# Performance work log

Hardware: AMD Instinct MI355X
Metric: run time of the kernel (lower is better)

Reference implementation:

```python
"""Hybrid streaming encoder trunk: one inference step for first-chunk and later-chunk requests.

Each of DEPTH layers: x += W_out [GLA group ; Diff-attention group](RMSNorm(x)), then x += SwiGLU(RMSNorm(x)); final RMSNorm.
One combined input projection per layer feeds both head groups (parallel, Hymba style).
Token mixers are chunk-causal (CHUNK = 64). GLA runs forward in time with per-frame causality.
Differential attention uses the block-causal chunk mask plus a shared T5 relative-position bias.

Inputs:
  x_prompt     (BATCH, SEQ, D_MODEL)        first SEQ frames of BATCH new streams, positions 0..SEQ-1
  x_sample     (DEC_BATCH, DEC_SEQ, D_MODEL) next frames of running streams, positions PAST_LEN..PAST_LEN+DEC_SEQ-1
  cache_diff_k (DEPTH, DEC_BATCH, PAST_LEN, DIFF_HEADS, 2*DIFF_HEAD_DIM)  keys [k1;k2] of the past frames
  cache_diff_v (DEPTH, DEC_BATCH, PAST_LEN, DIFF_HEADS, DIFF_DV)          values of the past frames
  state_gla    (DEPTH, DEC_BATCH, GLA_HEADS, GLA_DK, GLA_DV)              GLA recurrent matrix state
  + weights (see setup_inputs).
Output tuple:
  (y_prompt        (BATCH, SEQ, D_MODEL),
   y_sample        (DEC_BATCH, DEC_SEQ, D_MODEL),
   new_k_prompt    (DEPTH, BATCH, SEQ, DIFF_HEADS, 2*DIFF_HEAD_DIM),
   new_v_prompt    (DEPTH, BATCH, SEQ, DIFF_HEADS, DIFF_DV),
   new_gla_prompt  (DEPTH, BATCH, GLA_HEADS, GLA_DK, GLA_DV),
   new_k_sample    (DEPTH, DEC_BATCH, DEC_SEQ, DIFF_HEADS, 2*DIFF_HEAD_DIM),
   new_v_sample    (DEPTH, DEC_BATCH, DEC_SEQ, DIFF_HEADS, DIFF_DV),
   new_gla_sample  (DEPTH, DEC_BATCH, GLA_HEADS, GLA_DK, GLA_DV))
"""
import math
import jax, jax.numpy as jnp
from jax import lax

D_MODEL = 1024
BATCH = 1
SEQ = 16384
DEPTH = 4
DEC_BATCH = 16
DEC_SEQ = 64
PAST_LEN = 4096

CHUNK = 64
Q_BLOCK = 128
MIX_WIDTH = D_MODEL
GLA_WIDTH = MIX_WIDTH // 2
GLA_HEADS = 4
GLA_DV = GLA_WIDTH // GLA_HEADS
GLA_DK = GLA_DV // 2
GLA_GATE_RANK = 16
GLA_GATE_NORMALIZER = 16.0
DIFF_WIDTH = MIX_WIDTH - GLA_WIDTH
DIFF_HEADS = 4
DIFF_DV = DIFF_WIDTH // DIFF_HEADS
DIFF_HEAD_DIM = DIFF_DV // 2
DIFF_KDIM = 2 * DIFF_HEAD_DIM
T5_BUCKETS = 32
T5_MAX_DIST = 128
D_FF = ((8 * D_MODEL // 3 + 255) // 256) * 256
NEG_INF = -1e30
RMS_EPS = 1e-6
IN_SPLITS = (GLA_HEADS * GLA_DK, GLA_HEADS * GLA_DK, GLA_WIDTH, GLA_WIDTH, GLA_GATE_RANK,
             DIFF_HEADS * DIFF_KDIM, DIFF_HEADS * DIFF_KDIM, DIFF_WIDTH)
D_IN = 2 * GLA_HEADS * GLA_DK + 2 * GLA_WIDTH + GLA_GATE_RANK + 2 * DIFF_HEADS * DIFF_KDIM + DIFF_WIDTH


def split_points():
    pts, acc = [], 0
    for s in IN_SPLITS[:-1]:
        acc += s
        pts.append(acc)
    return pts


def rmsnorm(x, g):
    xf = x.astype(jnp.float32)
    y = xf * lax.rsqrt(jnp.mean(xf * xf, axis=-1, keepdims=True) + RMS_EPS)
    return (y * g.astype(jnp.float32)).astype(x.dtype)


def t5_bucket(rel):
    """Bidirectional T5 bucket of rel = key_pos - query_pos (int32) -> [0, T5_BUCKETS)."""
    nb = T5_BUCKETS // 2
    max_exact = nb // 2
    ret = jnp.where(rel > 0, nb, 0)
    n = jnp.abs(rel)
    nf = jnp.maximum(n, 1).astype(jnp.float32)
    large = max_exact + (jnp.log(nf / max_exact) / math.log(T5_MAX_DIST / max_exact)
                         * (nb - max_exact)).astype(jnp.int32)
    large = jnp.minimum(large, nb - 1)
    return ret + jnp.where(n < max_exact, n, large)


def gla_chunk(S, q, k, v, log_a):
    """One block of the per-frame causal GLA recurrence S_t = diag(a_t) S_{t-1} + k_t^T v_t, o_t = q_t S_t.
    S [B,H,DK,DV]; q,k,log_a [B,L,H,DK]; v [B,L,H,DV]. Returns (S_new, o [B,L,H,DV] float32)."""
    L = q.shape[1]
    b = jnp.cumsum(log_a.astype(jnp.float32), axis=1)
    causal = jnp.tril(jnp.ones((L, L), dtype=bool))
    rel = b[:, :, None] - b[:, None, :]
    decay = jnp.exp(jnp.where(causal[None, :, :, None, None], rel, NEG_INF))
    scores = jnp.einsum('bthd,bshd,btshd->bhts', q, k, decay)
    o_intra = jnp.einsum('bhts,bshv->bthv', scores, v)
    o_inter = jnp.einsum('bthd,bhdv->bthv', q * jnp.exp(b), S)
    b_last = b[:, -1]
    k_dec = k * jnp.exp(b_last[:, None] - b)
    S_new = jnp.exp(b_last)[..., None] * S + jnp.einsum('bshd,bshv->bhdv', k_dec, v)
    return S_new.astype(S.dtype), (o_intra + o_inter).astype(jnp.float32)


def gla_prompt(q, k, v, log_a):
    B, T = q.shape[:2]
    n = T // CHUNK

    def to_chunks(a):
        return jnp.moveaxis(a.reshape(B, n, CHUNK, *a.shape[2:]), 1, 0)

    S0 = jnp.zeros((B, GLA_HEADS, GLA_DK, GLA_DV), jnp.float32)
    S_fin, o = lax.scan(lambda S, c: gla_chunk(S, *c), S0,
                        (to_chunks(q), to_chunks(k), to_chunks(v), to_chunks(log_a)))
    o = jnp.moveaxis(o, 0, 1).reshape(B, T, GLA_HEADS, GLA_DV)
    return o, S_fin


def diff_attend(q, k, v, qpos, kpos, lam, rel_bias):
    """Differential attention. q [B,Q,H,2,d], k [B,K,H,2,d], v [B,K,H,DV] -> [B,Q,H,DV] float32."""
    logits = jnp.einsum('bqhmd,bkhmd->bhmqk', q, k).astype(jnp.float32) * (DIFF_HEAD_DIM ** -0.5)
    bias = jnp.transpose(rel_bias[t5_bucket(kpos[None, :] - qpos[:, None])].astype(jnp.float32), (2, 0, 1))
    allowed = (kpos[None, :] // CHUNK) <= (qpos[:, None] // CHUNK)
    logits = jnp.where(allowed, logits + bias[None, :, None], NEG_INF)
    p = jax.nn.softmax(logits, axis=-1)
    a = p[:, :, 0] - lam * p[:, :, 1]
    return jnp.einsum('bhqk,bkhv->bqhv', a, v.astype(jnp.float32))


def diff_prompt(q, k, v, lam, rel_bias):
    B, T = q.shape[:2]
    nb = T // Q_BLOCK
    qb = jnp.moveaxis(q.reshape(B, nb, Q_BLOCK, *q.shape[2:]), 1, 0)
    starts = jnp.arange(nb, dtype=jnp.int32) * Q_BLOCK
    kpos = jnp.arange(T, dtype=jnp.int32)

    def block(args):
        qblk, s = args
        return diff_attend(qblk, k, v, s + jnp.arange(Q_BLOCK, dtype=jnp.int32), kpos, lam, rel_bias)

    o = lax.map(block, (qb, starts))
    return jnp.moveaxis(o, 0, 1).reshape(B, T, DIFF_HEADS, DIFF_DV)


def run_trunk(x, past_k, past_v, gla_state, w_in, gla_w_alpha2, gla_b_alpha, gla_norm_g,
              diff_lambda, diff_norm_g, w_out, norm_mix_g, norm_ffn_g, w_ffn_in, w_ffn_out,
              final_norm_g, rel_bias):
    """past_k / past_v / gla_state are None for first-chunk requests."""
    B, T, _ = x.shape
    new_k, new_v, new_s = [], [], []
    for l in range(DEPTH):
        xn = rmsnorm(x, norm_mix_g[l])
        gq, gk, gv, gg, glr, dq, dk, dv = jnp.split(xn @ w_in[l], split_points(), axis=-1)
        q = gq.reshape(B, T, GLA_HEADS, GLA_DK) * (GLA_DK ** -0.5)
        k = gk.reshape(B, T, GLA_HEADS, GLA_DK)
        v = gv.reshape(B, T, GLA_HEADS, GLA_DV)
        z = (glr @ gla_w_alpha2[l] + gla_b_alpha[l]).astype(jnp.float32)
        log_a = (jax.nn.log_sigmoid(z) / GLA_GATE_NORMALIZER).reshape(B, T, GLA_HEADS, GLA_DK)
        if gla_state is None:
            o_gla, s_fin = gla_prompt(q, k, v, log_a)
        else:
            s_fin, o_gla = gla_chunk(gla_state[l], q, k, v, log_a)
        o_gla = rmsnorm(o_gla, gla_norm_g[l]).reshape(B, T, GLA_WIDTH) * jax.nn.silu(gg.astype(jnp.float32))
        lam_init = 0.8 - 0.6 * math.exp(-0.3 * l)
        lp = diff_lambda[l].astype(jnp.float32)
        lam = jnp.exp(jnp.sum(lp[0] * lp[1])) - jnp.exp(jnp.sum(lp[2] * lp[3])) + lam_init
        qd = dq.reshape(B, T, DIFF_HEADS, 2, DIFF_HEAD_DIM)
        kd = dk.reshape(B, T, DIFF_HEADS, 2, DIFF_HEAD_DIM)
        vd = dv.reshape(B, T, DIFF_HEADS, DIFF_DV)
        if past_k is None:
            o_diff = diff_prompt(qd, kd, vd, lam, rel_bias)
        else:
            P = past_k.shape[2]
            k_all = jnp.concatenate([past_k[l].reshape(B, P, DIFF_HEADS, 2, DIFF_HEAD_DIM), kd], axis=1)
            v_all = jnp.concatenate([past_v[l], vd], axis=1)
            qpos = P + jnp.arange(T, dtype=jnp.int32)
            kpos = jnp.arange(P + T, dtype=jnp.int32)
            o_diff = diff_attend(qd, k_all, v_all, qpos, kpos, lam, rel_bias)
        o_diff = rmsnorm(o_diff, diff_norm_g[l]).reshape(B, T, DIFF_WIDTH) * (1.0 - lam_init)
        x = x + jnp.concatenate([o_gla, o_diff], axis=-1).astype(x.dtype) @ w_out[l]
        hn = rmsnorm(x, norm_ffn_g[l])
        gate, up = jnp.split(hn @ w_ffn_in[l], 2, axis=-1)
        x = x + (jax.nn.silu(gate) * up) @ w_ffn_out[l]
        new_k.append(dk.reshape(B, T, DIFF_HEADS, DIFF_KDIM))
        new_v.append(vd)
        new_s.append(s_fin)
    y = rmsnorm(x, final_norm_g)
    return y, jnp.stack(new_k), jnp.stack(new_v), jnp.stack(new_s)


def setup_inputs(seed: int = 0) -> dict:
    key = jax.random.key(seed)
    ks = jax.random.split(key, 18)
    f32 = jnp.float32

    def nrm(k, shape, scale):
        return jax.random.normal(k, shape, f32) * scale

    return {
        'x_prompt': nrm(ks[0], (BATCH, SEQ, D_MODEL), 1.0),
        'x_sample': nrm(ks[1], (DEC_BATCH, DEC_SEQ, D_MODEL), 1.0),
        'cache_diff_k': nrm(ks[2], (DEPTH, DEC_BATCH, PAST_LEN, DIFF_HEADS, DIFF_KDIM), 1.0),
        'cache_diff_v': nrm(ks[3], (DEPTH, DEC_BATCH, PAST_LEN, DIFF_HEADS, DIFF_DV), 1.0),
        'state_gla': nrm(ks[4], (DEPTH, DEC_BATCH, GLA_HEADS, GLA_DK, GLA_DV), 0.5),
        'w_in': nrm(ks[5], (DEPTH, D_MODEL, D_IN), D_MODEL ** -0.5),
        'gla_w_alpha2': nrm(ks[6], (DEPTH, GLA_GATE_RANK, GLA_HEADS * GLA_DK), GLA_GATE_RANK ** -0.5),
        'gla_b_alpha': nrm(ks[7], (DEPTH, GLA_HEADS * GLA_DK), 0.1),
        'gla_norm_g': 1.0 + nrm(ks[8], (DEPTH, GLA_DV), 0.02),
        'diff_lambda': nrm(ks[9], (DEPTH, 4, DIFF_HEAD_DIM), 0.1),
        'diff_norm_g': 1.0 + nrm(ks[10], (DEPTH, DIFF_DV), 0.02),
        'w_out': nrm(ks[11], (DEPTH, MIX_WIDTH, D_MODEL), MIX_WIDTH ** -0.5),
        'norm_mix_g': 1.0 + nrm(ks[12], (DEPTH, D_MODEL), 0.02),
        'norm_ffn_g': 1.0 + nrm(ks[13], (DEPTH, D_MODEL), 0.02),
        'w_ffn_in': nrm(ks[14], (DEPTH, D_MODEL, 2 * D_FF), D_MODEL ** -0.5),
        'w_ffn_out': nrm(ks[15], (DEPTH, D_FF, D_MODEL), D_FF ** -0.5),
        'final_norm_g': 1.0 + nrm(ks[16], (D_MODEL,), 0.02),
        'rel_bias': nrm(ks[17], (T5_BUCKETS, DIFF_HEADS), 0.5),
    }


def reference(x_prompt, x_sample, cache_diff_k, cache_diff_v, state_gla, w_in, gla_w_alpha2,
              gla_b_alpha, gla_norm_g, diff_lambda, diff_norm_g, w_out, norm_mix_g, norm_ffn_g,
              w_ffn_in, w_ffn_out, final_norm_g, rel_bias):
    y_prompt, new_k_prompt, new_v_prompt, new_gla_prompt = run_trunk(
        x_prompt, None, None, None, w_in, gla_w_alpha2, gla_b_alpha, gla_norm_g, diff_lambda,
        diff_norm_g, w_out, norm_mix_g, norm_ffn_g, w_ffn_in, w_ffn_out, final_norm_g, rel_bias)
    y_sample, new_k_sample, new_v_sample, new_gla_sample = run_trunk(
        x_sample, cache_diff_k, cache_diff_v, state_gla, w_in, gla_w_alpha2, gla_b_alpha, gla_norm_g,
        diff_lambda, diff_norm_g, w_out, norm_mix_g, norm_ffn_g, w_ffn_in, w_ffn_out, final_norm_g, rel_bias)
    return (y_prompt, y_sample, new_k_prompt, new_v_prompt, new_gla_prompt,
            new_k_sample, new_v_sample, new_gla_sample)
```

## Files before the change

kernel.hip:

```cpp
#include <hip/hip_runtime.h>
#include <cstdio>
#include <cstdint>
namespace pg8 {
#define PG8_LAS __attribute__((address_space(3)))
typedef unsigned short bf16_t;
typedef short bf16x8 __attribute__((ext_vector_type(8)));
typedef float f32x4 __attribute__((ext_vector_type(4)));
typedef unsigned u32x4 __attribute__((ext_vector_type(4)));
constexpr int BM = 256, BK = 64, HALF = 128, HTB = HALF * BK * 2  , STAGE_BYTES = 8 * HTB, NXCD = 8, WGM = 8;

__host__ __device__ __forceinline__ int lds_byte(int r, int c) { const int st = (r >> 4) * 2 + (c >> 5), rr = r & 15, cc = c & 31, ob = rr * 64 + cc * 2; return st * 1024 + (ob ^ (((ob >> 9) & 1) << 5)); }
__host__ __device__ __forceinline__ void stage_rc(int b, int& R, int& C) { const int st = b / 1024, sb = b % 1024, swz = sb ^ (((sb >> 9) & 1) << 5); R = (st >> 1) * 16 + swz / 64; C = (st & 1) * 32 + (swz % 64) / 2; }
__host__ __device__ __forceinline__ int perm32(int rho) { const int n = rho >> 4, i = rho & 15; return 8 * (i >> 2) + 4 * n + (i & 3); }

struct Unit { int pm, pn; };
struct Gemm { const bf16_t* A; const bf16_t* Bt; int M, N, K; };

struct StaticOrder {
    int nM, nN, nwg, G, c;
    __host__ __device__ void init(int M, int N, int G_, int c_) { nM = M / BM; nN = N / BM; nwg = nM * nN; G = G_; c = c_; }
    __host__ __device__ bool next(int i, Unit& u) const {
        const long L = (long)i * G + c; if (L >= nwg) return false;
        int wgid = (int)L; { const int q = nwg / NXCD, r = nwg % NXCD, xcd = wgid % NXCD, off = wgid / NXCD; wgid = (xcd < r ? xcd * (q + 1) : r * (q + 1) + (xcd - r) * q) + off; }
        const int nig = WGM * nN, gid = wgid / nig, fm = gid * WGM, gsz = (nM - fm) < WGM ? (nM - fm) : WGM;
        u.pm = fm + ((wgid % nig) % gsz); u.pn = (wgid % nig) / gsz; return true;
    }
    __device__ __forceinline__ void a_ready(const Unit&) const {}
    __device__ __forceinline__ void done(const Unit&) const {}
};

__device__ __forceinline__ unsigned cvt_pk_bf16(float lo, float hi) { unsigned r; asm volatile("v_cvt_pk_bf16_f32 %0, %1, %2" : "=v"(r) : "v"(lo), "v"(hi)); return r; }
__device__ __forceinline__ float silu_f(float v) { return v * __builtin_amdgcn_rcpf(1.f + __expf(-v)); }
__device__ __forceinline__ float logsig_f(float z) { return fminf(z, 0.f) - log1pf(__expf(-fabsf(z))); }

constexpr int IN_N = 3328;
constexpr int PROMPT_ROWS = 16384;

struct EpiIn {
    static constexpr bool PERM = true, AFTER_DRAIN = false;
    unsigned char* ws; float* out; int layer;
    size_t act_off, loga_off;
    __device__ __forceinline__ void operator()(const f32x4 (&acc)[2][2][4][2], const Unit& u, int wr, int wc, int fr, int fq) const {
        const int row0 = u.pm * BM + wr * 64 + fr; const int pn = u.pn; const int cl0 = wc * 32 + 8 * fq;
        float* fo = nullptr; int fld = 512;
        if (pn == 2) { fo = (float*)(ws + loga_off) + (size_t)row0 * 256 + cl0; fld = 256; }
        else if (pn >= 9) { const bool samp = (u.pm >= PROMPT_ROWS / BM); const bool isv = (pn >= 11);
            const size_t b = samp ? (isv ? (size_t)87162880 : (size_t)85065728) + (size_t)layer * 524288 : (isv ? (size_t)51380224 : (size_t)17825792) + (size_t)layer * 8388608;
            fo = out + b + (size_t)(row0 - (samp ? PROMPT_ROWS : 0)) * 512 + ((pn - 9) & 1) * 256 + cl0; }
        bf16_t* ab = (bf16_t*)(ws + act_off) + (size_t)row0 * IN_N + pn * BM + cl0;
#pragma unroll
        for (int ai = 0; ai < 2; ++ai)
#pragma unroll
            for (int m = 0; m < 4; ++m) { const size_t ro = (size_t)(ai * HALF + m * 16);
#pragma unroll
                for (int bj = 0; bj < 2; ++bj) { f32x4 v0 = acc[ai][bj][m][0], v1 = acc[ai][bj][m][1];
                    u32x4 w; w.x = cvt_pk_bf16(v0[0], v0[1]); w.y = cvt_pk_bf16(v0[2], v0[3]); w.z = cvt_pk_bf16(v1[0], v1[1]); w.w = cvt_pk_bf16(v1[2], v1[3]);
                    *(u32x4*)(ab + ro * IN_N + bj * HALF) = w;
                    if (fo) { *(f32x4*)(fo + ro * fld + bj * HALF) = v0; *(f32x4*)(fo + ro * fld + bj * HALF + 4) = v1; } } }
    }
};

struct EpiSwi {
    static constexpr bool PERM = true, AFTER_DRAIN = false;
    bf16_t* H; int ldh;
    __device__ __forceinline__ void operator()(const f32x4 (&acc)[2][2][4][2], const Unit& u, int wr, int wc, int fr, int fq) const {
        const int row0 = u.pm * BM + wr * 64 + fr; bf16_t* hb = H + (size_t)row0 * ldh + u.pn * HALF + wc * 32 + 8 * fq;
#pragma unroll
        for (int ai = 0; ai < 2; ++ai)
#pragma unroll
            for (int m = 0; m < 4; ++m) { const f32x4 g0 = acc[ai][0][m][0], g1 = acc[ai][0][m][1], u0 = acc[ai][1][m][0], u1 = acc[ai][1][m][1];
                u32x4 w; w.x = cvt_pk_bf16(silu_f(g0[0]) * u0[0], silu_f(g0[1]) * u0[1]); w.y = cvt_pk_bf16(silu_f(g0[2]) * u0[2], silu_f(g0[3]) * u0[3]);
                w.z = cvt_pk_bf16(silu_f(g1[0]) * u1[0], silu_f(g1[1]) * u1[1]); w.w = cvt_pk_bf16(silu_f(g1[2]) * u1[2], silu_f(g1[3]) * u1[3]);
                *(u32x4*)(hb + (size_t)(ai * HALF + m * 16) * ldh) = w; }
    }
};

struct EpiRes {
    static constexpr bool PERM = true, AFTER_DRAIN = false;
    const float* srcp; const float* srcs; float* dst;
    __device__ __forceinline__ void operator()(const f32x4 (&acc)[2][2][4][2], const Unit& u, int wr, int wc, int fr, int fq) const {
        const int row0 = u.pm * BM + wr * 64 + fr; const int c0 = u.pn * BM + wc * 32 + 8 * fq;
        const bool samp = (u.pm >= PROMPT_ROWS / BM);
        const float* sb = (samp ? srcs + (size_t)(row0 - PROMPT_ROWS) * 1024 : srcp + (size_t)row0 * 1024) + c0;
        float* db = dst + (size_t)row0 * 1024 + c0;
#pragma unroll
        for (int ai = 0; ai < 2; ++ai)
#pragma unroll
            for (int m = 0; m < 4; ++m) { const size_t ro = (size_t)(ai * HALF + m * 16) * 1024;
#pragma unroll
                for (int bj = 0; bj < 2; ++bj) { const f32x4 s0 = *(const f32x4*)(sb + ro + bj * HALF), s1 = *(const f32x4*)(sb + ro + bj * HALF + 4);
                    *(f32x4*)(db + ro + bj * HALF) = s0 + acc[ai][bj][m][0]; *(f32x4*)(db + ro + bj * HALF + 4) = s1 + acc[ai][bj][m][1]; }
                asm volatile("" ::: "memory"); }
    }
};
template <class Epi, class Sched, bool ALIGN_EPI = false, bool SP2 = false>
__device__ __forceinline__ void gemm_phase(PG8_LAS unsigned char* lds, const Gemm g, const Sched& S, const Epi& E) {
    int tid_ = threadIdx.x; asm volatile("" : "+v"(tid_));
    const int tid = tid_, wid = __builtin_amdgcn_readfirstlane(tid >> 6), lane = tid & 63, wr = wid >> 2, wc = wid & 3, fr = lane & 15, fq = lane >> 4;
    const int K = g.K, nt = K / BK;
    unsigned voffA[2], voffB[2];
#pragma unroll
    for (int i = 0; i < 2; ++i) { int R, C; stage_rc(tid * 16 + i * 8192, R, C); const int Rb = Epi::PERM ? ((R & ~31) + perm32(R & 31)) : R;
        voffA[i] = (unsigned)(R * K + C) * 2u; voffB[i] = (unsigned)(Rb * K + C) * 2u; }
    const size_t kstep = (size_t)(BK * 2);
    const size_t hstep = (size_t)HALF * K * 2;
    const size_t tstep = 2 * hstep;
    const unsigned ldsw = (unsigned)wid * 1024u;
    const int aoff = lds_byte(wr * 64 + fr, fq * 8), boff = lds_byte(wc * 32 + fr, fq * 8);
#define PG8_SA(b, h) (((b) * 2 + (h)) * HTB)
#define PG8_SB(b, h) ((4 + (b) * 2 + (h)) * HTB)
#define PG8_STAGE(bufoff, gbase, voff) do { _Pragma("unroll") for (int _i = 0; _i < 2; ++_i) \
        __builtin_amdgcn_global_load_lds((const unsigned*)((const char*)(gbase) + (voff)[_i]), (PG8_LAS unsigned*)(lds + (bufoff) + ldsw + _i * 8192), 16, 0, 0); } while (0)
#define PG8_LDA(dst, b, h) do { _Pragma("unroll") for (int m = 0; m < 4; ++m) _Pragma("unroll") for (int k = 0; k < 2; ++k) dst[m][k] = *(const PG8_LAS bf16x8*)(lds + PG8_SA(b, h) + aoff + m * 2048 + k * 1024); } while (0)
#define PG8_LDB(dst, b, h) do { _Pragma("unroll") for (int n = 0; n < 2; ++n) _Pragma("unroll") for (int k = 0; k < 2; ++k) dst[n][k] = *(const PG8_LAS bf16x8*)(lds + PG8_SB(b, h) + boff + n * 2048 + k * 1024); } while (0)
#define PG8_MMA(ai, bj, At, Bt) do { __builtin_amdgcn_s_setprio(1); _Pragma("unroll") for (int m = 0; m < 4; ++m) _Pragma("unroll") for (int n = 0; n < 2; ++n) _Pragma("unroll") for (int k = 0; k < 2; ++k) \
        acc[ai][bj][m][n] = __builtin_amdgcn_mfma_f32_16x16x32_bf16(Bt[n][k], At[m][k], acc[ai][bj][m][n], 0, 0, 0); __builtin_amdgcn_s_setprio(0); } while (0)
#define PG8_WAIT_V(n) asm volatile("s_waitcnt vmcnt(" #n ")" ::: "memory")
#define PG8_WAIT_L(n) asm volatile("s_waitcnt lgkmcnt(" #n ")" ::: "memory")
#define PG8_BAR __builtin_amdgcn_s_barrier()
#define PG8_SCHED __builtin_amdgcn_sched_barrier(0)
    Unit cur, nxt; int ui = 0;
    if (!S.next(0, cur)) return;
    f32x4 acc[2][2][4][2];
#pragma unroll
    for (int a = 0; a < 2; ++a)
#pragma unroll
        for (int b = 0; b < 2; ++b)
#pragma unroll
            for (int m = 0; m < 4; ++m)
#pragma unroll
                for (int n = 0; n < 2; ++n) acc[a][b][m][n] = (f32x4){0.f, 0.f, 0.f, 0.f};
    bf16x8 At[4][2], B0[2][2], B1[2][2];
    const char* cA = (const char*)g.A + (size_t)cur.pm * tstep; const char* cB = (const char*)g.Bt + (size_t)cur.pn * tstep;
    S.a_ready(cur);
    if constexpr (SP2) {
        PG8_STAGE(PG8_SB(0, 0), cB, voffB); PG8_STAGE(PG8_SB(0, 1), cB + hstep, voffB); PG8_STAGE(PG8_SA(0, 0), cA, voffA); PG8_STAGE(PG8_SA(0, 1), cA + hstep, voffA);
        if (wr == 1) PG8_BAR;
        PG8_WAIT_V(2); PG8_BAR;
        PG8_STAGE(PG8_SB(1, 0), cB + kstep, voffB); PG8_STAGE(PG8_SA(1, 0), cA + kstep, voffA); PG8_STAGE(PG8_SB(1, 1), cB + hstep + kstep, voffB);
        PG8_WAIT_V(6); PG8_BAR;
    } else {
        PG8_STAGE(PG8_SB(0, 0), cB, voffB); PG8_STAGE(PG8_SA(0, 0), cA, voffA); PG8_STAGE(PG8_SB(0, 1), cB + hstep, voffB); PG8_STAGE(PG8_SA(0, 1), cA + hstep, voffA);
        if (wr == 1) PG8_BAR;
        PG8_WAIT_V(4); PG8_BAR;
        PG8_STAGE(PG8_SB(1, 0), cB + kstep, voffB); PG8_STAGE(PG8_SA(1, 0), cA + kstep, voffA); PG8_STAGE(PG8_SB(1, 1), cB + hstep + kstep, voffB);
        PG8_WAIT_V(6); PG8_BAR;
    }
    for (;;) {
        const bool has_next = S.next(ui + 1, nxt);
        const char* nA = has_next ? (const char*)g.A + (size_t)nxt.pm * tstep : cA; const char* nB = has_next ? (const char*)g.Bt + (size_t)nxt.pn * tstep : cB;
        for (int t = 0; t < nt; t += 2) {
            const bool last = (t == nt - 2);
            const char* a1 = cA + (size_t)(t + 1) * kstep;
            const char* a2 = last ? nA : cA + (size_t)(t + 2) * kstep; const char* b2 = last ? nB : cB + (size_t)(t + 2) * kstep;
            const char* a3 = a2 + kstep; const char* b3 = b2 + kstep;
            if (last && has_next) S.a_ready(nxt);
            if constexpr (SP2) {
            PG8_LDB(B0, 0, 0); PG8_LDB(B1, 0, 1); PG8_SCHED; PG8_LDA(At, 0, 0); PG8_STAGE(PG8_SA(1, 1), a1 + hstep, voffA);
            PG8_WAIT_V(8); PG8_WAIT_L(0); PG8_BAR; PG8_MMA(0, 0, At, B0); PG8_MMA(0, 1, At, B1); PG8_BAR; PG8_SCHED;
            PG8_LDA(At, 0, 1); PG8_STAGE(PG8_SB(0, 0), b2, voffB); PG8_STAGE(PG8_SB(0, 1), b2 + hstep, voffB); PG8_STAGE(PG8_SA(0, 0), a2, voffA);
            PG8_WAIT_V(8); PG8_WAIT_L(0); PG8_BAR; PG8_MMA(1, 0, At, B0); PG8_MMA(1, 1, At, B1); PG8_BAR; PG8_SCHED;
            PG8_LDB(B0, 1, 0); PG8_LDB(B1, 1, 1); PG8_SCHED; PG8_LDA(At, 1, 0); PG8_STAGE(PG8_SA(0, 1), a2 + hstep, voffA);
            PG8_WAIT_V(8); PG8_WAIT_L(0); PG8_BAR; PG8_MMA(0, 0, At, B0); PG8_MMA(0, 1, At, B1); PG8_BAR; PG8_SCHED;
            PG8_LDA(At, 1, 1); PG8_STAGE(PG8_SB(1, 0), b3, voffB); PG8_STAGE(PG8_SB(1, 1), b3 + hstep, voffB); PG8_STAGE(PG8_SA(1, 0), a3, voffA);
            PG8_WAIT_V(8); PG8_WAIT_L(0); PG8_BAR; PG8_MMA(1, 0, At, B0); PG8_MMA(1, 1, At, B1); PG8_BAR; PG8_SCHED;
            } else {
            PG8_LDB(B0, 0, 0); PG8_SCHED; PG8_LDA(At, 0, 0); PG8_STAGE(PG8_SA(1, 1), a1 + hstep, voffA);
            PG8_WAIT_L(8); PG8_BAR; PG8_WAIT_L(0); PG8_MMA(0, 0, At, B0); PG8_BAR; PG8_SCHED;
            PG8_LDB(B1, 0, 1); PG8_STAGE(PG8_SB(0, 0), b2, voffB);
            PG8_BAR; PG8_WAIT_L(0); PG8_MMA(0, 1, At, B1); PG8_BAR;
            PG8_LDA(At, 0, 1); PG8_STAGE(PG8_SA(0, 0), a2, voffA);
            PG8_BAR; PG8_WAIT_L(0); PG8_MMA(1, 0, At, B0); PG8_BAR; PG8_SCHED;
            PG8_STAGE(PG8_SB(0, 1), b2 + hstep, voffB);
            PG8_WAIT_V(6); PG8_BAR; PG8_MMA(1, 1, At, B1); PG8_BAR;
            PG8_LDB(B0, 1, 0); PG8_SCHED; PG8_LDA(At, 1, 0); PG8_STAGE(PG8_SA(0, 1), a2 + hstep, voffA);
            PG8_WAIT_L(8); PG8_BAR; PG8_WAIT_L(0); PG8_MMA(0, 0, At, B0); PG8_BAR; PG8_SCHED;
            PG8_LDB(B1, 1, 1); PG8_STAGE(PG8_SB(1, 0), b3, voffB);
            PG8_BAR; PG8_WAIT_L(0); PG8_MMA(0, 1, At, B1); PG8_BAR;
            PG8_LDA(At, 1, 1); PG8_STAGE(PG8_SA(1, 0), a3, voffA);
            PG8_BAR; PG8_WAIT_L(0); PG8_MMA(1, 0, At, B0); PG8_BAR; PG8_SCHED;
            PG8_STAGE(PG8_SB(1, 1), b3 + hstep, voffB);
            PG8_WAIT_V(6); PG8_BAR; PG8_MMA(1, 1, At, B1); PG8_BAR;
            }
        }
        if constexpr (ALIGN_EPI) { if (wr == 0) PG8_BAR; }
        if constexpr (!Epi::AFTER_DRAIN) { E(acc, cur, wr, wc, fr, fq); S.done(cur); }
        if (!has_next) break;
#pragma unroll
        for (int a = 0; a < 2; ++a)
#pragma unroll
            for (int b = 0; b < 2; ++b)
#pragma unroll
                for (int m = 0; m < 4; ++m)
#pragma unroll
                    for (int n = 0; n < 2; ++n) acc[a][b][m][n] = (f32x4){0.f, 0.f, 0.f, 0.f};
        cur = nxt; cA = nA; cB = nB; ++ui;
        if constexpr (ALIGN_EPI) { if (wr == 1) PG8_BAR; }
    }
    PG8_WAIT_V(0);
    if constexpr (!ALIGN_EPI) { if (wr == 0) PG8_BAR; }
    PG8_BAR;
    if constexpr (Epi::AFTER_DRAIN) { E.fused(acc, cur, wr, wc, fr, fq, lds, wid, lane); S.done(cur); }
#undef PG8_SA
#undef PG8_SB
#undef PG8_STAGE
#undef PG8_LDA
#undef PG8_LDB
#undef PG8_MMA
#undef PG8_WAIT_V
#undef PG8_WAIT_L
#undef PG8_BAR
#undef PG8_SCHED
}
}
constexpr int NWAVES = 8;
constexpr int DM = 1024, SEQ = 16384, DEPTH = 4, DECB = 16, DECS = 64, PAST = 4096;
constexpr int M = SEQ + DECB * DECS;
constexpr int NIN = pg8::IN_N;
constexpr int DFF = 2816, NF1 = 2 * DFF;
constexpr int WIN_ORIG = 3088;
constexpr int NCHUNK = M / 64;
constexpr int NPCH = SEQ / 64;
constexpr float RMS_EPS = 1e-6f;
constexpr size_t OY = 0, OK_P = 17825792, OV_P = 51380224, OG_P = 84934656, OK_S = 85065728, OV_S = 87162880, OG_S = 89260032, OUT_TOTAL = 91357184;

constexpr size_t MiB = 1u << 20;
constexpr size_t WS_CTL = 0, CTL_ZERO_BYTES = 1 * MiB;
constexpr size_t WS_W = 2 * MiB, W_LAYER = 25 * MiB;
constexpr size_t WO_IN = 0, WO_OUT = 6815744, WO_F1 = WO_OUT + 2 * MiB, WO_F2 = WO_F1 + 11 * MiB;
static_assert(WO_F2 + (size_t)DM * DFF * 2 == W_LAYER, "weight map");
constexpr size_t WS_X = 104 * MiB;
constexpr size_t WS_XN = 172 * MiB;
constexpr size_t WS_ACT = 206 * MiB;
constexpr size_t WS_MIX = 317 * MiB;
constexpr size_t WS_H = 351 * MiB;
constexpr size_t WS_LOGA = 445 * MiB;
constexpr size_t WS_U = 462 * MiB;
constexpr size_t WS_D = 496 * MiB;
constexpr size_t WS_SC = 497 * MiB;
constexpr size_t WS_OI = 529 * MiB;
constexpr size_t WS_QT = 563 * MiB;
constexpr size_t WS_END = 576 * MiB;
static_assert(WS_X + (size_t)M * DM * 4 <= WS_XN && WS_XN + (size_t)M * DM * 2 <= WS_ACT && WS_ACT + (size_t)M * NIN * 2 <= WS_MIX && WS_MIX + (size_t)M * DM * 2 <= WS_H &&
              WS_H + (size_t)M * DFF * 2 <= WS_LOGA && WS_LOGA + (size_t)M * 256 * 4 <= WS_U && WS_U + (size_t)NCHUNK * 4 * 64 * 128 * 4 <= WS_D && WS_D + (size_t)NCHUNK * 4 * 64 * 4 <= WS_SC &&
              WS_SC + (size_t)NPCH * 4 * 64 * 128 * 4 <= WS_OI && WS_OI + (size_t)M * 512 * 4 <= WS_QT && WS_QT + (size_t)M * 256 * 2 <= WS_END, "d_ws map");
constexpr int CW_TMO = 0, CW_CODE = 1;
constexpr int CW_BAR = 4096;
constexpr int CW_QUEUE = 16384;

constexpr int RING_OFF = 0, RING_BYTES = 131072;
constexpr int LDSCTL_OFF = RING_BYTES, MISC_OFF = LDSCTL_OFF + 320;
constexpr int LDS_BYTES = 147456;

#define GAS __attribute__((address_space(1)))
#define LAS __attribute__((address_space(3)))
typedef unsigned short bf16;
typedef unsigned v4u __attribute__((ext_vector_type(4)));
typedef unsigned v2u __attribute__((ext_vector_type(2)));
typedef float f32x4 __attribute__((ext_vector_type(4)));
typedef float f32x16 __attribute__((ext_vector_type(16)));
typedef short bf16x8 __attribute__((ext_vector_type(8)));
typedef short s16x4 __attribute__((ext_vector_type(4)));
typedef GAS unsigned gu32;
#define RLX_AGENT __ATOMIC_RELAXED, __HIP_MEMORY_SCOPE_AGENT
#define LDS_WAIT() asm volatile("s_waitcnt lgkmcnt(0)" ::: "memory")
#define VM_WAIT() asm volatile("s_waitcnt vmcnt(0)" ::: "memory")
__device__ __forceinline__ unsigned f2bf(float f) { unsigned u = __builtin_bit_cast(unsigned, f); return (u + 0x7fffu + ((u >> 16) & 1u)) >> 16; }
__device__ __forceinline__ unsigned pk2(float lo, float hi) { return f2bf(lo) | (f2bf(hi) << 16); }
__device__ __forceinline__ float bf2f(unsigned short b) { return __builtin_bit_cast(float, (unsigned)b << 16); }
__device__ __forceinline__ float wave_sum(float v) {
#pragma unroll
    for (int o = 1; o < 64; o <<= 1) v += __shfl_xor(v, o);
    return v;
}
#define XB_TMO      128
#define XB_XCNT(j)  (256  + 64 * (j))
#define XB_XSUB(j)  (1280 + 64 * (j))
#define XB_XGEN(j)  (2304 + 64 * (j))
#define XB_TOP      3328
#define XB_TOPGEN   3392
#define XCD_BAR_WORDS 3456
#define XB_SPIN_CAP (1u << 18)

__device__ __forceinline__ unsigned xb_ld(unsigned* p)              { return __hip_atomic_load(p, __ATOMIC_RELAXED, __HIP_MEMORY_SCOPE_AGENT); }
__device__ __forceinline__ unsigned xb_add(unsigned* p, unsigned v) { return __hip_atomic_fetch_add(p, v, __ATOMIC_RELAXED, __HIP_MEMORY_SCOPE_AGENT); }
__device__ __forceinline__ unsigned xb_xcc_id() { return (unsigned)__builtin_amdgcn_s_getreg((3 << 11) | 20) & 0xFu; }
#define XB_SPIN(cond, bar) do { unsigned _sp = 0; while (cond) { __builtin_amdgcn_s_sleep(1); \
    if ((++_sp & 255u) == 0u) { if (xb_ld(&(bar)[XB_TMO])) break; if (_sp > XB_SPIN_CAP) { atomicAdd(&(bar)[XB_TMO], 1u); break; } } } } while (0)

struct XcdBarrier {
    unsigned* bar; unsigned x;
    volatile LAS unsigned* st;
};

__device__ __forceinline__ XcdBarrier xcd_barrier_post(unsigned* bar, volatile LAS unsigned* st) {
    XcdBarrier b; b.bar = bar; b.x = xb_xcc_id(); b.st = st;
    if (threadIdx.x == 0) (void)xb_add(&bar[XB_XCNT(b.x)], 1u);
    return b;
}
__device__ __forceinline__ void xcd_barrier_complete(unsigned* bar, unsigned x, unsigned& nloc, unsigned& nx) {
    const unsigned G = gridDim.x * gridDim.y * gridDim.z;
    unsigned sum, cnt, mine, sp = 0u;
    for (;;) {
        sum = 0u; cnt = 0u; mine = 0u;
#pragma unroll
        for (unsigned j = 0; j < 16; ++j) { const unsigned c = xb_ld(&bar[XB_XCNT(j)]); sum += c; cnt += (c > 0u) ? 1u : 0u; mine = (j == x) ? c : mine; }
        if (sum == G) break;
        __builtin_amdgcn_s_sleep(1);
        if ((++sp & 255u) == 0u) { if (xb_ld(&bar[XB_TMO])) break; if (sp > XB_SPIN_CAP) { atomicAdd(&bar[XB_TMO], 1u); break; } }
    }
    nloc = mine > 0u ? mine : 1u; nx = cnt > 0u ? cnt : 1u;
}

__device__ __forceinline__ void xcd_barrier(const XcdBarrier& b) {
    asm volatile("s_waitcnt vmcnt(0)" ::: "memory");
    __syncthreads();
    if (threadIdx.x == 0) {
        unsigned* bar = b.bar;
        __builtin_amdgcn_s_waitcnt(0);
        unsigned nloc = b.st[0], nx = b.st[1];
        if (nloc == 0u) { xcd_barrier_complete(bar, b.x, nloc, nx); b.st[0] = nloc; b.st[1] = nx; }
        const unsigned old = xb_add(&bar[XB_XSUB(b.x)], 1u);
        const unsigned gen = old / nloc;
        if (old + 1u == (gen + 1u) * nloc) {
            __builtin_amdgcn_fence(__ATOMIC_RELEASE, "agent");
            asm volatile("s_waitcnt vmcnt(0)" ::: "memory");
            const unsigned og = xb_add(&bar[XB_TOP], 1u);
            const unsigned tg = og / nx;
            if (og + 1u == (tg + 1u) * nx) xb_add(&bar[XB_TOPGEN], 1u);
            else XB_SPIN(xb_ld(&bar[XB_TOPGEN]) == tg, bar);
            __builtin_amdgcn_fence(__ATOMIC_ACQUIRE, "agent");
            xb_add(&bar[XB_XGEN(b.x)], 1u);
            asm volatile("s_waitcnt vmcnt(0)" ::: "memory");
        } else {
            XB_SPIN(xb_ld(&bar[XB_XGEN(b.x)]) == gen, bar);
            __builtin_amdgcn_fence(__ATOMIC_ACQUIRE, "agent");
            asm volatile("s_waitcnt vmcnt(0)" ::: "memory");
        }
    }
    __syncthreads();
}
struct Frame {
    LAS unsigned char* lds;
};
__device__ __forceinline__ int grid_n() { return (int)gridDim.x; }
__device__ __forceinline__ int vcu_id() { const int G = (int)gridDim.x, bx = (int)blockIdx.x; return (G % 8 == 0) ? (bx % 8) * (G / 8) + bx / 8 : bx; }
__device__ __forceinline__ int fresh_tid() { int t = threadIdx.x; asm volatile("" : "+v"(t)); return t; }

__device__ __forceinline__ void tr_store(LAS float* scr, bf16* WT, int K, int dstrow0, int k0, int lane) {
    LDS_WAIT(); asm volatile("" ::: "memory");
    const int c = lane & 7;
#pragma unroll
    for (int j = 0; j < 4; ++j) { const int n = (lane >> 3) + 8 * j; const LAS float* s = scr + (8 * c) * 33 + n;
        v4u o; o.x = pk2(s[0 * 33], s[1 * 33]); o.y = pk2(s[2 * 33], s[3 * 33]); o.z = pk2(s[4 * 33], s[5 * 33]); o.w = pk2(s[6 * 33], s[7 * 33]);
        *(GAS v4u*)(WT + (size_t)(dstrow0 + n) * K + k0 + 8 * c) = o; }
    LDS_WAIT(); asm volatile("" ::: "memory");
}
__device__ __forceinline__ void tr_item(const float* W, int ld, int K, int srccol0, bf16* WT, int dstrow0, int k0, LAS float* scr, int lane) {
#pragma unroll 8
    for (int i = 0; i < 32; ++i) { const int kk = 2 * i + (lane >> 5); scr[kk * 33 + (lane & 31)] = W[(size_t)(k0 + kk) * ld + srccol0 + (lane & 31)]; }
    tr_store(scr, WT, K, dstrow0, k0, lane);
}
__device__ __forceinline__ void tr_item_z(const float* Win, const float* a2, int n0z, bf16* WT, int k0, LAS float* scr, int lane) {
    float av[16];
#pragma unroll
    for (int r = 0; r < 16; ++r) av[r] = a2[r * 256 + n0z + (lane & 31)];
    for (int i = 0; i < 32; ++i) { const int kk = 2 * i + (lane >> 5); const float* wr_ = Win + (size_t)(k0 + kk) * WIN_ORIG + 1536; float s = 0.f;
#pragma unroll
        for (int r = 0; r < 16; ++r) s = fmaf(wr_[r], av[r], s);
        scr[kk * 33 + (lane & 31)] = s; }
    tr_store(scr, WT, DM, 512 + n0z, k0, lane);
}

struct Args { const float* in[18]; float* out; unsigned char* ws; };
constexpr int PTAB_OFF = MISC_OFF + 128;
__device__ __forceinline__ const float* inp(const Frame& F, int i) {
    const volatile LAS unsigned* t = (const volatile LAS unsigned*)(F.lds + PTAB_OFF) + 2 * i;
    const unsigned lo = __builtin_amdgcn_readfirstlane(t[0]), hi = __builtin_amdgcn_readfirstlane(t[1]);
    return (const float*)(((unsigned long long)hi << 32) | lo);
}
__device__ __forceinline__ float* outp(const Frame& F) { return (float*)inp(F, 18); }
__device__ __forceinline__ unsigned char* wsp(const Frame& F) { return (unsigned char*)inp(F, 19); }

__device__ __forceinline__ void p0_prologue(Frame& F) {
    const int tid_ = fresh_tid(), lane_ = tid_ & 63, wave_ = __builtin_amdgcn_readfirstlane(tid_ >> 6);
    LAS float* scr = (LAS float*)(F.lds + RING_OFF + wave_ * 16384);
    const int gw = vcu_id() * NWAVES + wave_, NGW = grid_n() * NWAVES;
    constexpr int I_IN = 16 * 104, I_OUT = 16 * 32, I_F1 = 16 * 176, I_F2 = 44 * 32, I_L = I_IN + I_OUT + I_F1 + I_F2;
    for (int it = gw; it < DEPTH * I_L; it += NGW) {
        const int l = it / I_L; int r = it % I_L;
        unsigned char* wl = wsp(F) + WS_W + (size_t)l * W_LAYER;
        if (r < I_IN) { const int kb = r / 104, nb = r % 104, n0 = 32 * nb; const float* W = inp(F, 5) + (size_t)l * DM * WIN_ORIG;
            if (n0 >= 512 && n0 < 768) tr_item_z(W, inp(F, 6) + (size_t)l * 16 * 256, n0 - 512, (bf16*)(wl + WO_IN), 64 * kb, scr, lane_);
            else { const int src = n0 < 512 ? n0 : (n0 < 1792 ? n0 - 256 : n0 - 240); tr_item(W, WIN_ORIG, DM, src, (bf16*)(wl + WO_IN), n0, 64 * kb, scr, lane_); }
            continue; }
        r -= I_IN;
        if (r < I_OUT) { const int kb = r / 32, nb = r % 32; tr_item(inp(F, 11) + (size_t)l * DM * DM, DM, DM, 32 * nb, (bf16*)(wl + WO_OUT), 32 * nb, 64 * kb, scr, lane_); continue; }
        r -= I_OUT;
        if (r < I_F1) { const int kb = r / 176, nb = r % 176, n0 = 32 * nb, pn = n0 >> 8, j = n0 & 255; const int src = j < 128 ? 128 * pn + j : DFF + 128 * pn + (j - 128);
            tr_item(inp(F, 14) + (size_t)l * DM * NF1, NF1, DM, src, (bf16*)(wl + WO_F1), n0, 64 * kb, scr, lane_); continue; }
        r -= I_F1;
        { const int kb = r / 32, nb = r % 32; tr_item(inp(F, 15) + (size_t)l * DFF * DM, DM, DFF, 32 * nb, (bf16*)(wl + WO_F2), 32 * nb, 64 * kb, scr, lane_); }
    }
}

__device__ __forceinline__ void norm_rows_bf16(Frame& F, const float* srcp, const float* srcs, const float* g, bf16* XN) {
    const int tid_ = fresh_tid(), lane_ = tid_ & 63, wave_ = __builtin_amdgcn_readfirstlane(tid_ >> 6);
    const int gw = vcu_id() * NWAVES + wave_, NGW = grid_n() * NWAVES;
    f32x4 gv[4];
#pragma unroll
    for (int j = 0; j < 4; ++j) gv[j] = ((const GAS f32x4*)g)[lane_ + 64 * j];
    for (int m = gw; m < M; m += NGW) {
        const float* xrow = m < SEQ ? srcp + (size_t)m * DM : srcs + (size_t)(m - SEQ) * DM;
        const GAS f32x4* xr = (const GAS f32x4*)xrow + lane_;
        f32x4 v[4]; float s = 0.f;
#pragma unroll
        for (int j = 0; j < 4; ++j) { v[j] = xr[64 * j]; s += (v[j].x * v[j].x + v[j].y * v[j].y) + (v[j].z * v[j].z + v[j].w * v[j].w); }
        const float rstd = 1.f / sqrtf(wave_sum(s) * (1.f / DM) + RMS_EPS);
        GAS unsigned long long* o8 = (GAS unsigned long long*)(XN + (size_t)m * DM) + lane_;
#pragma unroll
        for (int j = 0; j < 4; ++j) { const f32x4 y = v[j] * rstd * gv[j]; o8[64 * j] = (unsigned long long)pk2(y.x, y.y) | ((unsigned long long)pk2(y.z, y.w) << 32); }
    }
}
__device__ __forceinline__ void norm_rows_f32(Frame& F, const float* src, const float* g, float* out) {
    const int tid_ = fresh_tid(), lane_ = tid_ & 63, wave_ = __builtin_amdgcn_readfirstlane(tid_ >> 6);
    const int gw = vcu_id() * NWAVES + wave_, NGW = grid_n() * NWAVES;
    f32x4 gv[4];
#pragma unroll
    for (int j = 0; j < 4; ++j) gv[j] = ((const GAS f32x4*)g)[lane_ + 64 * j];
    for (int m = gw; m < M; m += NGW) {
        const GAS f32x4* xr = (const GAS f32x4*)(src + (size_t)m * DM) + lane_;
        f32x4 v[4]; float s = 0.f;
#pragma unroll
        for (int j = 0; j < 4; ++j) { v[j] = xr[64 * j]; s += (v[j].x * v[j].x + v[j].y * v[j].y) + (v[j].z * v[j].z + v[j].w * v[j].w); }
        const float rstd = 1.f / sqrtf(wave_sum(s) * (1.f / DM) + RMS_EPS);
        GAS f32x4* o = (GAS f32x4*)(out + (size_t)m * DM) + lane_;
#pragma unroll
        for (int j = 0; j < 4; ++j) o[64 * j] = v[j] * rstd * gv[j];
    }
}

namespace att {
typedef float f32x8 __attribute__((ext_vector_type(8)));
typedef unsigned u32x4 __attribute__((ext_vector_type(4)));
constexpr float SCALE = 0.125f, THR = 8.f;
constexpr int SHM_V = 16384, SHM_K = 16384;
constexpr int OFF_V = 0, OFF_K = 2 * SHM_V, OFF_WS = 65536, OFF_TAB = OFF_WS + 2048, TAB_N = 384, OFF_LAM = OFF_TAB + 4 * TAB_N * 4, OFF_G3 = OFF_LAM + 256, OFF_QL = OFF_G3 + 1024, OFF_END = OFF_QL + 8 * 4096;
static_assert(OFF_END <= RING_BYTES, "attention LDS map");
#define KSWZ(row, colB) ((row) * 256 + ((colB) ^ (((row) & 7) << 4)))
#define SBAR() __builtin_amdgcn_sched_barrier(0)
__device__ __forceinline__ int crow(int r, int hi) { return (r & 3) + 8 * (r >> 2) + 4 * hi; }
__device__ __forceinline__ unsigned cvtpk(float lo, float hi) { unsigned r; asm volatile("v_cvt_pk_bf16_f32 %0, %1, %2" : "=v"(r) : "v"(lo), "v"(hi)); return r; }
template <bool F32> struct Stage;
template <> struct Stage<false> { using E = bf16; using T = bf16x8;
  __device__ static __forceinline__ T ld8(const E* p) { return *reinterpret_cast<const bf16x8*>(p); }
  __device__ static __forceinline__ bf16x8 tobf(T x) { return x; } };
template <> struct Stage<true> { using E = float; using T = f32x8;
  __device__ static __forceinline__ T ld8(const E* p) { return *reinterpret_cast<const f32x8*>(p); }
  __device__ static __forceinline__ bf16x8 tobf(T x) { u32x4 w = {cvtpk(x[0], x[1]), cvtpk(x[2], x[3]), cvtpk(x[4], x[5]), cvtpk(x[6], x[7])}; return __builtin_bit_cast(bf16x8, w); } };

__device__ __forceinline__ void partialSM(f32x16& p0, f32x16& p1, float& m_reg, float& mn, float& alpha) {
  constexpr float C = SCALE * 1.4426950408889634f;
  float pmax = p0[0];
#pragma unroll
  for (int r = 1; r < 16; ++r) pmax = fmaxf(pmax, p0[r]);
#pragma unroll
  for (int r = 0; r < 16; ++r) pmax = fmaxf(pmax, p1[r]);
  { auto rr = __builtin_amdgcn_permlane32_swap(__float_as_uint(pmax), __float_as_uint(pmax), false, false);
    pmax = fmaxf(__uint_as_float(rr[0]), __uint_as_float(rr[1])); }
  if (__builtin_expect(__all(pmax - m_reg <= THR / SCALE), 1)) { mn = m_reg; alpha = 1.f; }
  else { mn = fmaxf(m_reg, pmax); alpha = __builtin_amdgcn_exp2f((m_reg - mn) * C); m_reg = mn; }
  float mnC = -mn * C;
#pragma unroll
  for (int r = 0; r < 16; ++r) p0[r] = fmaf(p0[r], C, mnC);
#pragma unroll
  for (int r = 0; r < 16; ++r) p1[r] = fmaf(p1[r], C, mnC);
#pragma unroll
  for (int r = 0; r < 16; ++r) p0[r] = __builtin_amdgcn_exp2f(p0[r]);
}
__device__ __forceinline__ void finishSM(f32x16& p0, f32x16& p1, float alpha, float& l_reg, bf16x8& pa0, bf16x8& pa1, bf16x8& pa2, bf16x8& pa3) {
#pragma unroll
  for (int r = 0; r < 16; ++r) p1[r] = __builtin_amdgcn_exp2f(p1[r]);
  float ps = 0;
#pragma unroll
  for (int r = 0; r < 16; ++r) ps += p0[r];
#pragma unroll
  for (int r = 0; r < 16; ++r) ps += p1[r];
  { auto rr = __builtin_amdgcn_permlane32_swap(__float_as_uint(ps), __float_as_uint(ps), false, false);
    ps = __uint_as_float(rr[0]) + __uint_as_float(rr[1]); }
  l_reg = l_reg * alpha + ps;
#define PK4(P, BASE, OUT) do { unsigned a0 = cvtpk(P[BASE + 0], P[BASE + 1]), a1 = cvtpk(P[BASE + 2], P[BASE + 3]);   \
    unsigned b0 = cvtpk(P[BASE + 4], P[BASE + 5]), b1 = cvtpk(P[BASE + 6], P[BASE + 7]);                              \
    auto r0 = __builtin_amdgcn_permlane32_swap(a0, b0, false, false); auto r1 = __builtin_amdgcn_permlane32_swap(a1, b1, false, false); \
    u32x4 w = {r0[0], r1[0], r0[1], r1[1]}; OUT = __builtin_bit_cast(bf16x8, w); } while (0)
  PK4(p0, 0, pa0); PK4(p0, 8, pa1); PK4(p1, 0, pa2); PK4(p1, 8, pa3);
#undef PK4
}
template <bool QL>
__device__ __forceinline__ void qkt(f32x16& p0, f32x16& p1, const LAS char* Ks, const bf16x8* qr, const LAS char* ql, int r32, int hi, int g) {
  p0 = f32x16{}; p1 = f32x16{};
#pragma unroll
  for (int d0 = 0; d0 < 4; ++d0) { const int cb = ((g * 4 + d0) * 16 + hi * 8) * 2;
    const bf16x8 b0 = *(const LAS bf16x8*)(Ks + KSWZ(r32, cb));
    const bf16x8 b1 = *(const LAS bf16x8*)(Ks + KSWZ(32 + r32, cb));
    bf16x8 q; if constexpr (QL) q = *(const LAS bf16x8*)(ql + d0 * 1024); else q = qr[d0];
    p0 = __builtin_amdgcn_mfma_f32_32x32x16_bf16(b0, q, p0, 0, 0, 0);
    p1 = __builtin_amdgcn_mfma_f32_32x32x16_bf16(b1, q, p1, 0, 0, 0); }
}
__device__ __forceinline__ int v_st(int k, int c) { const int kk = (k & ~0xC) | ((k & 4) << 1) | ((k & 8) >> 1); return ((kk >> 3) * 4 + (c >> 5)) * 512 + ((kk & 7) * 32 + (c & 31)) * 2; }
__device__ __forceinline__ int v_rd_base(int lane) { return ((lane & 3) << 3) | (((lane >> 2) & 3) << 6) | (((lane >> 4) & 1) << 5) | (((lane >> 5) & 1) << 8); }
constexpr int v_rd_off(int d0, int ks, int half) { return d0 * 512 + ks * 4096 + half * 2048; }
template <int OFF> __device__ __forceinline__ s16x4 tr_read(int vb) {
  s16x4 r; asm volatile("ds_read_b64_tr_b16 %0, %1 offset:%2" : "=&v"(r) : "v"(vb), "i"(OFF) : "memory"); return r;
}
template <int D0> __device__ __forceinline__ void pv_one(f32x16& od, int vb, bf16x8 pa0, bf16x8 pa1, bf16x8 pa2, bf16x8 pa3) {
  const s16x4 l0 = tr_read<v_rd_off(D0, 0, 0)>(vb), h0 = tr_read<v_rd_off(D0, 0, 1)>(vb), l1 = tr_read<v_rd_off(D0, 1, 0)>(vb), h1 = tr_read<v_rd_off(D0, 1, 1)>(vb);
  const s16x4 l2 = tr_read<v_rd_off(D0, 2, 0)>(vb), h2 = tr_read<v_rd_off(D0, 2, 1)>(vb), l3 = tr_read<v_rd_off(D0, 3, 0)>(vb), h3 = tr_read<v_rd_off(D0, 3, 1)>(vb);
  asm volatile("s_waitcnt lgkmcnt(0)" ::: "memory"); SBAR();
#define PK(L, H) (bf16x8){L[0], L[1], L[2], L[3], H[0], H[1], H[2], H[3]}
  od = __builtin_amdgcn_mfma_f32_32x32x16_bf16(pa0, PK(l0, h0), od, 0, 0, 0);
  od = __builtin_amdgcn_mfma_f32_32x32x16_bf16(pa1, PK(l1, h1), od, 0, 0, 0);
  od = __builtin_amdgcn_mfma_f32_32x32x16_bf16(pa2, PK(l2, h2), od, 0, 0, 0);
  od = __builtin_amdgcn_mfma_f32_32x32x16_bf16(pa3, PK(l3, h3), od, 0, 0, 0);
#undef PK
}
__device__ __forceinline__ void pv_d0(f32x16* o, int vb, bf16x8 pa0, bf16x8 pa1, bf16x8 pa2, bf16x8 pa3) {
  pv_one<0>(o[0], vb, pa0, pa1, pa2, pa3); pv_one<1>(o[1], vb, pa0, pa1, pa2, pa3); pv_one<2>(o[2], vb, pa0, pa1, pa2, pa3); pv_one<3>(o[3], vb, pa0, pa1, pa2, pa3);
}

__device__ __forceinline__ int t5_bucket(int rel) {
  const int ret = rel > 0 ? 16 : 0; const int n = rel < 0 ? -rel : rel;
  if (n < 8) return ret + n;
  int large = 8 + (31 - __builtin_clz((unsigned)(n * n))) - 6; if (large > 15) large = 15;
  return ret + large;
}
__device__ __forceinline__ void attn_setup(LAS unsigned char* lds, const float* rel_bias, const float* lamp  , int layer) {
  const int tid = fresh_tid();
  LAS float* tab = (LAS float*)(lds + OFF_TAB);
  for (int e = tid; e < 4 * TAB_N; e += 512) { const int h = e / TAB_N, idx = e % TAB_N, rel = idx - 255;
    tab[e] = (rel_bias[t5_bucket(rel) * 4 + h] - rel_bias[15 * 4 + h]) * (1.f / SCALE); }
  if (tid < 64) { const float a = lamp[tid] * lamp[64 + tid], b = lamp[128 + tid] * lamp[192 + tid];
    const float sa = wave_sum(a), sb = wave_sum(b);
    if (tid == 0) { const float lam_init = 0.8f - 0.6f * expf(-0.3f * (float)layer);
      ((LAS float*)(lds + OFF_LAM))[0] = expf(sa) - expf(sb) + lam_init; ((LAS float*)(lds + OFF_LAM))[1] = 1.f - lam_init; } }
  __syncthreads();
}

template <bool SAMPLE>
__device__ __forceinline__ void attn_unit(LAS unsigned char* lds, const void* Kg_, const void* Vg_, const void* Kl_, const void* Vl_, const bf16* Qrow0, bf16* Orow0,
                                          int NT, int qpos0, int h, const float* gnorm) {
  using St = Stage<SAMPLE>; using E = typename St::E;
  constexpr int LDK = SAMPLE ? 512 : 3328;
  const E* Kg = (const E*)Kg_; const E* Vg = (const E*)Vg_; const E* Kl = (const E*)Kl_; const E* Vl = (const E*)Vl_;
  const int tid = fresh_tid(), wid = __builtin_amdgcn_readfirstlane(tid >> 6), lane = tid & 63, r32 = lane & 31, hi = lane >> 5;
  const int g = SAMPLE ? (wid & 1) : (wid >> 2), rb = SAMPLE ? ((wid >> 1) & 1) : (wid & 3); const bool live = SAMPLE ? (wid < 4) : true;
  LAS char* V_lds = (LAS char*)lds + OFF_V; LAS char* K_lds = (LAS char*)lds + OFF_K;
  LAS float* wsf = (LAS float*)(lds + OFF_WS) + wid * 64; LAS float* li_l = wsf; LAS float* al_l = wsf + 32;
  const LAS float* tab = (const LAS float*)(lds + OFF_TAB) + h * TAB_N;
  float m_reg = -1e30f, l_reg = 0; f32x16 o[4] = {}; bf16x8 qr[4];
  const bf16* Qw = Qrow0 + (size_t)(rb * 32 + r32) * 3328 + g * 64 + hi * 8;
  const LAS char* ql = (const LAS char*)lds + OFF_QL + wid * 4096 + lane * 16;
#pragma unroll
  for (int d0 = 0; d0 < 4; ++d0) { qr[d0] = *reinterpret_cast<const bf16x8*>(Qw + d0 * 16); if constexpr (SAMPLE) *(LAS bf16x8*)((LAS char*)lds + OFF_QL + wid * 4096 + lane * 16 + d0 * 1024) = qr[d0]; }
  const int qpos = qpos0 + rb * 32 + r32;
  const int sr = tid >> 4, sc = (tid & 15) * 8, vst0 = v_st(sr, sc), vst1 = v_st(32 + sr, sc);
  const int vb0 = (int)(unsigned)(uintptr_t)V_lds + v_rd_base(lane);
  constexpr int SD = SAMPLE ? 1 : 2;
  struct { typename St::T vs0, vs1, ks0, ks1; } sr_[SD];
#define KT_(t) (SAMPLE ? ((t) < 64 ? Kg + (size_t)(t) * 64 * LDK : Kl) : Kg + (size_t)(t) * 64 * LDK)
#define VT_(t) (SAMPLE ? ((t) < 64 ? Vg + (size_t)(t) * 64 * LDK : Vl) : Vg + (size_t)(t) * 64 * LDK)
#define SLOAD(i, t) do { const E* kb_ = KT_(t); const E* vb_ = VT_(t); sr_[i].vs0 = St::ld8(vb_ + (size_t)sr * LDK + sc); sr_[i].vs1 = St::ld8(vb_ + (size_t)(32 + sr) * LDK + sc); \
    sr_[i].ks0 = St::ld8(kb_ + (size_t)sr * LDK + sc); sr_[i].ks1 = St::ld8(kb_ + (size_t)(32 + sr) * LDK + sc); } while (0)
#define SWRITE(b, i) do { *(LAS bf16x8*)(V_lds + (b) * SHM_V + vst0) = St::tobf(sr_[i].vs0); *(LAS bf16x8*)(V_lds + (b) * SHM_V + vst1) = St::tobf(sr_[i].vs1); const int kc = sc * 2; \
    *(LAS bf16x8*)(K_lds + (b) * SHM_K + KSWZ(sr, kc)) = St::tobf(sr_[i].ks0); *(LAS bf16x8*)(K_lds + (b) * SHM_K + KSWZ(32 + sr, kc)) = St::tobf(sr_[i].ks1); } while (0)
#define SWAIT() do { if constexpr (SD == 1) asm volatile("s_waitcnt vmcnt(0)" ::: "memory"); else asm volatile("s_waitcnt vmcnt(4)" ::: "memory"); } while (0)
#define RESC(a) do { if (__any((a) < 1.f)) { if (hi == 0) al_l[r32] = (a); asm volatile("s_waitcnt lgkmcnt(0)" ::: "memory"); \
    _Pragma("unroll") for (int d = 0; d < 4; ++d) _Pragma("unroll") for (int r = 0; r < 16; ++r) o[d][r] *= al_l[crow(r, hi)]; } } while (0)
#define BIASMASK(P0, P1, j) do { if ((j) >= NT - 4) { const bool msk_ = SAMPLE ? ((j) == NT - 1) : ((j) == NT - 1 && rb < 2); \
    if (msk_) { _Pragma("unroll") for (int r = 0; r < 16; ++r) { P0[r] = -1e30f; P1[r] = -1e30f; } } \
    else { const int base_ = 64 * (j) - qpos + 255 + 4 * hi; \
      _Pragma("unroll") for (int r = 0; r < 16; ++r) { const int i0_ = base_ + (r & 3) + 8 * (r >> 2); P0[r] += tab[i0_]; P1[r] += tab[i0_ + 32]; } } } } while (0)
  f32x16 pA0, pA1, pB0, pB1; float mnA, mnB, alA = 1.f, alB = 1.f; bf16x8 pa0, pa1, pa2, pa3;
  constexpr int SE = 0, SO = SD - 1;
  SLOAD(SE, 0); asm volatile("s_waitcnt vmcnt(0)" ::: "memory"); SWRITE(0, SE); __syncthreads();
  if (live) { qkt<SAMPLE>(pA0, pA1, K_lds, qr, ql, r32, hi, g); BIASMASK(pA0, pA1, 0); partialSM(pA0, pA1, m_reg, mnA, alA); }
  SLOAD(SO, 1); if constexpr (SD == 2) { if (2 < NT) SLOAD(SE, 2); }
  SWAIT(); SWRITE(1, SO); __syncthreads();
  for (int j = 1; j + 1 < NT; j += 2) {
    SBAR(); if (live) { qkt<SAMPLE>(pB0, pB1, K_lds + SHM_K, qr, ql, r32, hi, g); finishSM(pA0, pA1, alA, l_reg, pa0, pa1, pa2, pa3); } SBAR();
    SLOAD(SO, j + SD); SBAR();
    if (live) { pv_d0(o, vb0, pa0, pa1, pa2, pa3); BIASMASK(pB0, pB1, j); partialSM(pB0, pB1, m_reg, mnB, alB); }
    __syncthreads(); SWAIT(); SWRITE(0, SE);
    if (live) RESC(alB);
    __syncthreads();
    SBAR(); if (live) { qkt<SAMPLE>(pA0, pA1, K_lds, qr, ql, r32, hi, g); finishSM(pB0, pB1, alB, l_reg, pa0, pa1, pa2, pa3); } SBAR();
    if (SD == 1 || j + 3 < NT) SLOAD(SE, j + 1 + SD);
    SBAR();
    if (live) { pv_d0(o, vb0 + SHM_V, pa0, pa1, pa2, pa3); BIASMASK(pA0, pA1, j + 1); partialSM(pA0, pA1, m_reg, mnA, alA); }
    __syncthreads(); SWAIT(); SWRITE(1, SO);
    if (live) RESC(alA);
    __syncthreads();
  }
  SBAR();
  if (live) { qkt<SAMPLE>(pB0, pB1, K_lds + SHM_K, qr, ql, r32, hi, g); finishSM(pA0, pA1, alA, l_reg, pa0, pa1, pa2, pa3); SBAR();
    pv_d0(o, vb0, pa0, pa1, pa2, pa3); BIASMASK(pB0, pB1, NT - 1); partialSM(pB0, pB1, m_reg, mnB, alB); }
  __syncthreads();
  if (live) { RESC(alB); finishSM(pB0, pB1, alB, l_reg, pa0, pa1, pa2, pa3); SBAR(); pv_d0(o, vb0 + SHM_V, pa0, pa1, pa2, pa3); }
  if (hi == 0) li_l[r32] = l_reg;
  asm volatile("s_waitcnt lgkmcnt(0)" ::: "memory");
  float rli[16];
#pragma unroll
  for (int r = 0; r < 16; ++r) rli[r] = __builtin_amdgcn_rcpf(li_l[crow(r, hi)]);
  __syncthreads();
  LAS float* X = (LAS float*)lds + rb * 4096 + lane;
  if (live && g == 1) {
#pragma unroll
    for (int r = 0; r < 16; ++r)
#pragma unroll
      for (int d0 = 0; d0 < 4; ++d0) X[(r * 4 + d0) * 64] = o[d0][r] * rli[r];
  }
  __syncthreads();
  if (live && g == 0) {
    const float lam = ((const LAS float*)(lds + OFF_LAM))[0], osc = ((const LAS float*)(lds + OFF_LAM))[1];
    float ss[16];
#pragma unroll
    for (int r = 0; r < 16; ++r) { float s = 0.f;
#pragma unroll
      for (int d0 = 0; d0 < 4; ++d0) { const float od = o[d0][r] * rli[r] - lam * X[(r * 4 + d0) * 64]; o[d0][r] = od; s += od * od; }
      ss[r] = s; }
#pragma unroll
    for (int r = 0; r < 16; ++r) { float s = ss[r]; s += __shfl_xor(s, 1); s += __shfl_xor(s, 2); s += __shfl_xor(s, 4); s += __shfl_xor(s, 8); s += __shfl_xor(s, 16);
      ss[r] = osc / sqrtf(s * (1.f / 128.f) + RMS_EPS); }
    float gn[4];
#pragma unroll
    for (int d0 = 0; d0 < 4; ++d0) gn[d0] = gnorm[d0 * 32 + r32];
    bf16* Ow = Orow0 + (size_t)(rb * 32) * 1024 + r32;
#pragma unroll
    for (int r = 0; r < 16; ++r) { const int orow = crow(r, hi);
#pragma unroll
      for (int d0 = 0; d0 < 4; ++d0) Ow[(size_t)orow * 1024 + d0 * 32] = (bf16)f2bf(o[d0][r] * ss[r] * gn[d0]); }
  }
  __syncthreads();
#undef KT_
#undef VT_
#undef SLOAD
#undef SWRITE
#undef SWAIT
#undef RESC
#undef BIASMASK
}

__device__ __forceinline__ void attn_unit_sample(LAS unsigned char* lds, const float* Kg, const float* Vg, const float* Kl, const float* Vl, const bf16* Qrow0, bf16* Orow0,
                                                 int qpos0, int h, const float* gnorm) {
  using St = Stage<true>; constexpr int LDK = 512, NT = 65;
  const int tid = fresh_tid(), wid = __builtin_amdgcn_readfirstlane(tid >> 6), lane = tid & 63, r32 = lane & 31, hi = lane >> 5;
  const int g = wid & 1, rb = (wid >> 1) & 1; const bool live = wid < 4;
  LAS char* V_lds = (LAS char*)lds + OFF_V; LAS char* K_lds = (LAS char*)lds + OFF_K;
  LAS float* wsf = (LAS float*)(lds + OFF_WS) + wid * 64; LAS float* li_l = wsf; LAS float* al_l = wsf + 32;
  const LAS float* tab = (const LAS float*)(lds + OFF_TAB) + h * TAB_N;
  float m_reg = -1e30f, l_reg = 0; f32x16 o[4] = {}; bf16x8 qr[4];
  const bf16* Qw = Qrow0 + (size_t)(rb * 32 + r32) * 3328 + g * 64 + hi * 8;
#pragma unroll
  for (int d0 = 0; d0 < 4; ++d0) qr[d0] = *reinterpret_cast<const bf16x8*>(Qw + d0 * 16);
  const int qpos = qpos0 + rb * 32 + r32;
  const int sr = tid >> 4, sc = (tid & 15) * 8, vst0 = v_st(sr, sc), vst1 = v_st(32 + sr, sc);
  const int vb0 = (int)(unsigned)(uintptr_t)V_lds + v_rd_base(lane);
  typename St::T vs0, vs1, ks0, ks1;
#define SLOAD1(t) do { const float* kb_ = (t) < 64 ? Kg + (size_t)(t) * 64 * LDK : Kl; const float* vb_ = (t) < 64 ? Vg + (size_t)(t) * 64 * LDK : Vl; \
    vs0 = St::ld8(vb_ + (size_t)sr * LDK + sc); vs1 = St::ld8(vb_ + (size_t)(32 + sr) * LDK + sc); ks0 = St::ld8(kb_ + (size_t)sr * LDK + sc); ks1 = St::ld8(kb_ + (size_t)(32 + sr) * LDK + sc); } while (0)
#define SWRITE1(b) do { *(LAS bf16x8*)(V_lds + (b) * SHM_V + vst0) = St::tobf(vs0); *(LAS bf16x8*)(V_lds + (b) * SHM_V + vst1) = St::tobf(vs1); const int kc = sc * 2; \
    *(LAS bf16x8*)(K_lds + (b) * SHM_K + KSWZ(sr, kc)) = St::tobf(ks0); *(LAS bf16x8*)(K_lds + (b) * SHM_K + KSWZ(32 + sr, kc)) = St::tobf(ks1); } while (0)
  SLOAD1(0); asm volatile("s_waitcnt vmcnt(0)" ::: "memory"); SWRITE1(0); __syncthreads();
  for (int j = 0; j < NT; ++j) {
    const int bsel = j & 1;
    if (j + 1 < NT) SLOAD1(j + 1);
    SBAR();
    if (live) { f32x16 p0, p1; float mn, al; bf16x8 pa0, pa1, pa2, pa3;
      qkt<false>(p0, p1, K_lds + bsel * SHM_K, qr, nullptr, r32, hi, g);
      if (j >= NT - 3) { const int base_ = 64 * j - qpos + 255 + 4 * hi;
#pragma unroll
        for (int r = 0; r < 16; ++r) { const int i0_ = base_ + (r & 3) + 8 * (r >> 2); p0[r] += tab[i0_]; p1[r] += tab[i0_ + 32]; } }
      partialSM(p0, p1, m_reg, mn, al);
      if (__any(al < 1.f)) { if (hi == 0) al_l[r32] = al; asm volatile("s_waitcnt lgkmcnt(0)" ::: "memory");
#pragma unroll
        for (int d = 0; d < 4; ++d)
#pragma unroll
          for (int r = 0; r < 16; ++r) o[d][r] *= al_l[crow(r, hi)]; }
      finishSM(p0, p1, al, l_reg, pa0, pa1, pa2, pa3); SBAR();
      pv_d0(o, vb0 + bsel * SHM_V, pa0, pa1, pa2, pa3); }
    SBAR();
    if (j + 1 < NT) { asm volatile("s_waitcnt vmcnt(0)" ::: "memory"); SWRITE1(bsel ^ 1); }
    __syncthreads();
  }
#undef SLOAD1
#undef SWRITE1
  if (hi == 0) li_l[r32] = l_reg;
  asm volatile("s_waitcnt lgkmcnt(0)" ::: "memory");
  float rli[16];
#pragma unroll
  for (int r = 0; r < 16; ++r) rli[r] = __builtin_amdgcn_rcpf(li_l[crow(r, hi)]);
  LAS float* X = (LAS float*)lds + rb * 4096 + lane;
  if (live && g == 1) {
#pragma unroll
    for (int r = 0; r < 16; ++r)
#pragma unroll
      for (int d0 = 0; d0 < 4; ++d0) X[(r * 4 + d0) * 64] = o[d0][r] * rli[r];
  }
  __syncthreads();
  if (live && g == 0) {
    const float lam = ((const LAS float*)(lds + OFF_LAM))[0], osc = ((const LAS float*)(lds + OFF_LAM))[1];
    float ss[16];
#pragma unroll
    for (int r = 0; r < 16; ++r) { float s = 0.f;
#pragma unroll
      for (int d0 = 0; d0 < 4; ++d0) { const float od = o[d0][r] * rli[r] - lam * X[(r * 4 + d0) * 64]; o[d0][r] = od; s += od * od; }
      ss[r] = s; }
#pragma unroll
    for (int r = 0; r < 16; ++r) { float s = ss[r]; s += __shfl_xor(s, 1); s += __shfl_xor(s, 2); s += __shfl_xor(s, 4); s += __shfl_xor(s, 8); s += __shfl_xor(s, 16);
      ss[r] = osc / sqrtf(s * (1.f / 128.f) + RMS_EPS); }
    float gn[4];
#pragma unroll
    for (int d0 = 0; d0 < 4; ++d0) gn[d0] = gnorm[d0 * 32 + r32];
    bf16* Ow = Orow0 + (size_t)(rb * 32) * 1024 + r32;
#pragma unroll
    for (int r = 0; r < 16; ++r) { const int orow = crow(r, hi);
#pragma unroll
      for (int d0 = 0; d0 < 4; ++d0) Ow[(size_t)orow * 1024 + d0 * 32] = (bf16)f2bf(o[d0][r] * ss[r] * gn[d0]); }
  }
  __syncthreads();
}
#undef KSWZ
#undef SBAR
}

namespace gla {
constexpr int P72 = 72;
constexpr int L_TOT = 0, L_DL = 2048, L_QT = 4096, L_KT = L_QT + 64 * P72 * 2, L_KDT = L_KT + 64 * P72 * 2, L_A = L_KDT + 64 * P72 * 2, L_VT = L_A + 64 * P72 * 2, L_END = L_VT + 128 * P72 * 2;
static_assert(L_END <= RING_BYTES, "gla LDS map");
__device__ __forceinline__ int crow(int r, int hi) { return (r & 3) + 8 * (r >> 2) + 4 * hi; }
__device__ __forceinline__ float logsig(float z) { return fminf(z, 0.f) - log1pf(__expf(-fabsf(z))); }
__device__ __forceinline__ bf16x8 ldsfrag(const LAS unsigned char* img, int row, int k0) { return *(const LAS bf16x8*)(img + (row * P72 + k0) * 2); }

__device__ __forceinline__ void g1_unit(LAS unsigned char* lds, int c, int h, int layer, const bf16* ACT, const float* LOGA, const float* balpha  ,
                                        float* UT, float* Dw, float* OI, bf16* QT, bf16* SCT, const float* state_in  , float* state_out  ) {
    const int tid = fresh_tid(), wid = __builtin_amdgcn_readfirstlane(tid >> 6), lane = tid & 63, r = lane & 31, hh = lane >> 5;
    const int row0 = 64 * c;
    LAS float* TOT = (LAS float*)(lds + L_TOT); LAS float* DL = (LAS float*)(lds + L_DL);
    LAS unsigned char* Qi = lds + L_QT; LAS unsigned char* Ki = lds + L_KT; LAS unsigned char* KDi = lds + L_KDT; LAS unsigned char* Ai = lds + L_A; LAS unsigned char* Vi = lds + L_VT;
    { const int d = lane, tg = wid, t0 = 8 * tg;
      const float bal = balpha[h * 64 + d];
      float cs[8]; float run = 0.f;
#pragma unroll
      for (int i = 0; i < 8; ++i) { const float z = LOGA[(size_t)(row0 + t0 + i) * 256 + h * 64 + d] + bal; run += logsig(z) * 0.0625f; cs[i] = run; }
      float qv[8], kv[8];
#pragma unroll
      for (int i = 0; i < 8; ++i) { const bf16* ap = ACT + (size_t)(row0 + t0 + i) * NIN + h * 64 + d; qv[i] = bf2f(ap[0]); kv[i] = bf2f(ap[256]); }
      TOT[tg * 64 + d] = run;
#pragma unroll
      for (int k = 0; k < 2; ++k) { const int ci = tid + 512 * k, s = ci >> 4, jc = (ci & 15) * 8;
        const bf16x8 v = *(const bf16x8*)(ACT + (size_t)(row0 + s) * NIN + 768 + h * 128 + jc);
#pragma unroll
        for (int e = 0; e < 8; ++e) *(LAS short*)(Vi + ((jc + e) * P72 + s) * 2) = v[e]; }
      __syncthreads();
      float off = 0.f, blast = 0.f;
#pragma unroll
      for (int g2 = 0; g2 < 8; ++g2) { const float tv = TOT[g2 * 64 + d]; blast += tv; if (g2 < tg) off += tv; }
      unsigned kd[4];
      float kdf[8];
#pragma unroll
      for (int i = 0; i < 8; ++i) { const float b = off + cs[i]; const float eb = __expf(b);
        const float qt = qv[i] * 0.125f * eb, kt = kv[i] * __expf(-b); kdf[i] = kv[i] * __expf(blast - b);
        const unsigned short qb = (unsigned short)f2bf(qt);
        *(LAS unsigned short*)(Qi + ((t0 + i) * P72 + d) * 2) = qb; *(LAS unsigned short*)(Ki + ((t0 + i) * P72 + d) * 2) = (unsigned short)f2bf(kt);
        QT[(size_t)(row0 + t0 + i) * 256 + h * 64 + d] = qb; }
#pragma unroll
      for (int i = 0; i < 4; ++i) kd[i] = pk2(kdf[2 * i], kdf[2 * i + 1]);
      *(LAS v4u*)(KDi + (d * P72 + t0) * 2) = (v4u){kd[0], kd[1], kd[2], kd[3]};
      if (tg == 0) { const float Dd = __expf(blast); DL[d] = Dd; Dw[(size_t)(c * 4 + h) * 64 + d] = Dd; }
    }
    __syncthreads();
    if (wid < 3) { const int sb = (wid == 2), tb = (wid >= 1); f32x16 acc = {};
#pragma unroll
      for (int kk = 0; kk < 4; ++kk) acc = __builtin_amdgcn_mfma_f32_32x32x16_bf16(ldsfrag(Ki, sb * 32 + r, kk * 16 + 8 * hh), ldsfrag(Qi, tb * 32 + r, kk * 16 + 8 * hh), acc, 0, 0, 0);
      const int t = tb * 32 + r;
#pragma unroll
      for (int q = 0; q < 4; ++q) { const int s0 = sb * 32 + 8 * q + 4 * hh; float v[4];
#pragma unroll
        for (int e = 0; e < 4; ++e) v[e] = (s0 + e <= t) ? acc[4 * q + e] : 0.f;
        *(LAS v2u*)(Ai + (t * P72 + s0) * 2) = (v2u){pk2(v[0], v[1]), pk2(v[2], v[3])}; }
    } else if (wid == 3) {
#pragma unroll
      for (int q = 0; q < 4; ++q) *(LAS v2u*)(Ai + (r * P72 + 32 + 8 * q + 4 * hh) * 2) = (v2u){0u, 0u};
    } else {
      const int jb = wid - 4, j = jb * 32 + r;
#pragma unroll
      for (int db = 0; db < 2; ++db) { f32x16 acc = {};
#pragma unroll
        for (int kk = 0; kk < 4; ++kk) acc = __builtin_amdgcn_mfma_f32_32x32x16_bf16(ldsfrag(KDi, db * 32 + r, kk * 16 + 8 * hh), ldsfrag(Vi, j, kk * 16 + 8 * hh), acc, 0, 0, 0);
        if (c < NPCH) {
#pragma unroll
          for (int q = 0; q < 4; ++q) { const int d0 = db * 32 + 8 * q + 4 * hh;
            *(f32x4*)(UT + ((size_t)(c * 4 + h) * 128 + j) * 64 + d0) = (f32x4){acc[4 * q], acc[4 * q + 1], acc[4 * q + 2], acc[4 * q + 3]}; }
        } else { const int b = c - NPCH; const size_t sbase = (size_t)(b * 4 + h) * 8192;
#pragma unroll
          for (int q = 0; q < 4; ++q) { const int d0 = db * 32 + 8 * q + 4 * hh; float si[4];
#pragma unroll
            for (int e = 0; e < 4; ++e) { si[e] = state_in[sbase + (size_t)(d0 + e) * 128 + j]; state_out[sbase + (size_t)(d0 + e) * 128 + j] = DL[d0 + e] * si[e] + acc[4 * q + e]; }
            *(v2u*)(SCT + ((size_t)(c * 4 + h) * 128 + j) * 64 + d0) = (v2u){pk2(si[0], si[1]), pk2(si[2], si[3])}; }
        }
      }
    }
    __syncthreads();
    { const int jb = wid >> 1, tb = wid & 1; f32x16 acc = {};
#pragma unroll
      for (int kk = 0; kk < 4; ++kk) acc = __builtin_amdgcn_mfma_f32_32x32x16_bf16(ldsfrag(Vi, jb * 32 + r, kk * 16 + 8 * hh), ldsfrag(Ai, tb * 32 + r, kk * 16 + 8 * hh), acc, 0, 0, 0);
      float* op = OI + (size_t)(row0 + tb * 32 + r) * 512 + h * 128 + jb * 32 + 4 * hh;
#pragma unroll
      for (int q = 0; q < 4; ++q) *(f32x4*)(op + 8 * q) = (f32x4){acc[4 * q], acc[4 * q + 1], acc[4 * q + 2], acc[4 * q + 3]}; }
    __syncthreads();
}

__device__ __forceinline__ void g2_group(LAS unsigned char* lds, int eg, const float* UT, const float* Dw, bf16* SCT, float* gout  ) {
    const int tid = fresh_tid(); const int el = tid & 127, seg = tid >> 7; const int e = eg * 128 + el; const int h = e >> 13, j = (e >> 6) & 127, d = e & 63;
    LAS float* PL = (LAS float*)lds;
    const size_t ustride = 4 * 128 * 64, dstride = 4 * 64;
    const float* up = UT + ((size_t)h * 128 + j) * 64 + d + (size_t)(64 * seg) * ustride; const float* dp = Dw + h * 64 + d + (size_t)(64 * seg) * dstride;
    float P = 1.f, L = 0.f;
#pragma unroll 8
    for (int cc = 0; cc < 64; ++cc) { const float Dv = dp[(size_t)cc * dstride], Uv = up[(size_t)cc * ustride]; L = fmaf(Dv, L, Uv); P *= Dv; }
    PL[(seg * 128 + el) * 2] = P; PL[(seg * 128 + el) * 2 + 1] = L;
    __syncthreads();
    float S = 0.f;
    for (int s2 = 0; s2 < seg; ++s2) S = fmaf(PL[(s2 * 128 + el) * 2], S, PL[(s2 * 128 + el) * 2 + 1]);
    bf16* sp = SCT + ((size_t)h * 128 + j) * 64 + d + (size_t)(64 * seg) * ustride;
#pragma unroll 8
    for (int cc = 0; cc < 64; ++cc) { const float Dv = dp[(size_t)cc * dstride], Uv = up[(size_t)cc * ustride]; sp[(size_t)cc * ustride] = (bf16)f2bf(S); S = fmaf(Dv, S, Uv); }
    if (seg == 3) gout[((size_t)h * 64 + d) * 128 + j] = S;
    __syncthreads();
}

__device__ __forceinline__ void g3_unit(LAS float* part, int c, int h, const bf16* ACT, const float* OI, const bf16* QT, const bf16* SCT, const float* gnorm  , bf16* MIX) {
    const int tid = fresh_tid(), wid = __builtin_amdgcn_readfirstlane(tid >> 6), lane = tid & 63, r = lane & 31, hh = lane >> 5;
    const int jb = wid >> 1, tb = wid & 1; const int row = 64 * c + tb * 32 + r;
    f32x16 acc = {};
    const bf16* ap = SCT + ((size_t)(c * 4 + h) * 128 + jb * 32 + r) * 64 + 8 * hh; const bf16* bp = QT + (size_t)row * 256 + h * 64 + 8 * hh;
#pragma unroll
    for (int kk = 0; kk < 4; ++kk) acc = __builtin_amdgcn_mfma_f32_32x32x16_bf16(*(const bf16x8*)(ap + kk * 16), *(const bf16x8*)(bp + kk * 16), acc, 0, 0, 0);
    const int j0 = jb * 32 + 4 * hh;
    const float* oip = OI + (size_t)row * 512 + h * 128 + j0;
    float ss = 0.f;
#pragma unroll
    for (int q = 0; q < 4; ++q) { const f32x4 oi = *(const f32x4*)(oip + 8 * q);
#pragma unroll
      for (int e = 0; e < 4; ++e) { acc[4 * q + e] += oi[e]; ss += acc[4 * q + e] * acc[4 * q + e]; } }
    ss += __shfl_xor(ss, 32);
    if (hh == 0) part[wid * 32 + r] = ss;
    __syncthreads();
    const float tot = part[tb * 32 + r] + part[(tb + 2) * 32 + r] + part[(tb + 4) * 32 + r] + part[(tb + 6) * 32 + r];
    const float rstd = 1.f / sqrtf(tot * (1.f / 128.f) + RMS_EPS);
    const bf16* gp = ACT + (size_t)row * NIN + 1280 + h * 128 + j0; bf16* mp = MIX + (size_t)row * 1024 + h * 128 + j0;
#pragma unroll
    for (int q = 0; q < 4; ++q) { const v2u gg = *(const v2u*)(gp + 8 * q); const f32x4 gn = *(const f32x4*)(gnorm + j0 + 8 * q);
      float gv[4] = {bf2f((unsigned short)(gg.x & 0xffffu)), bf2f((unsigned short)(gg.x >> 16)), bf2f((unsigned short)(gg.y & 0xffffu)), bf2f((unsigned short)(gg.y >> 16))}; float y[4];
#pragma unroll
      for (int e = 0; e < 4; ++e) { const float sg = gv[e] / (1.f + __expf(-gv[e])); y[e] = acc[4 * q + e] * rstd * gn[e] * sg; }
      *(v2u*)(mp + 8 * q) = (v2u){pk2(y[0], y[1]), pk2(y[2], y[3])}; }
    __syncthreads();
}
}

__global__ void __launch_bounds__(NWAVES * 64, 2) hymba_fwd(Args args) {
    extern __shared__ __attribute__((aligned(16))) unsigned char lds[];
    Frame F;
    F.lds = (LAS unsigned char*)lds;
    for (int u = threadIdx.x; u < (LDS_BYTES - LDSCTL_OFF) / 4; u += NWAVES * 64) ((LAS unsigned*)(F.lds + LDSCTL_OFF))[u] = 0u;
    __syncthreads();
    if (threadIdx.x == 0) { LAS unsigned long long* t = (LAS unsigned long long*)(F.lds + PTAB_OFF);
#pragma unroll
        for (int i = 0; i < 18; ++i) t[i] = (unsigned long long)args.in[i];
        t[18] = (unsigned long long)args.out; t[19] = (unsigned long long)args.ws; }
    __syncthreads();
#define CTL_ ((gu32*)(wsp(F) + WS_CTL))
    (void)xcd_barrier_post((unsigned*)(CTL_ + CW_BAR), (volatile LAS unsigned*)(F.lds + MISC_OFF) + 8);
#define GRID_BAR() do { XcdBarrier b_; b_.bar = (unsigned*)(CTL_ + CW_BAR); b_.x = xb_xcc_id(); b_.st = (volatile LAS unsigned*)(F.lds + MISC_OFF) + 8; xcd_barrier(b_); } while (0)

#define WSB(off) (wsp(F) + (off))
#define X_ ((float*)WSB(WS_X))
#define XN_ ((bf16*)WSB(WS_XN))
#define ACT_ ((bf16*)WSB(WS_ACT))
#define MIX_ ((bf16*)WSB(WS_MIX))
#define HB_ ((bf16*)WSB(WS_H))
#define LOGA_ ((float*)WSB(WS_LOGA))

#ifndef SKIP_P0
    p0_prologue(F);
#endif
    GRID_BAR();

    for (int l = 0; l < DEPTH; ++l) {
#define WL_ (WSB(WS_W) + (size_t)l * W_LAYER)
#define SRCP_ (l == 0 ? inp(F, 0) : (const float*)X_)
#define SRCS_ (l == 0 ? inp(F, 1) : (const float*)X_ + (size_t)SEQ * DM)
        norm_rows_bf16(F, SRCP_, SRCS_, inp(F, 12) + (size_t)l * DM, XN_);
        GRID_BAR();
#ifndef SKIP_IN
        { pg8::Gemm g{XN_, (const bf16*)(WL_ + WO_IN), M, NIN, DM}; pg8::StaticOrder S; S.init(M, NIN, grid_n(), (int)blockIdx.x);
          pg8::EpiIn E{wsp(F), outp(F), l, WS_ACT, WS_LOGA};
          pg8::gemm_phase<pg8::EpiIn, pg8::StaticOrder, true, true>(F.lds + RING_OFF, g, S, E); }
#endif
        GRID_BAR();
        for (int u = blockIdx.x; u < NCHUNK * 4; u += grid_n())
#ifndef SKIP_G1
            gla::g1_unit(F.lds + RING_OFF, u >> 2, u & 3, l, ACT_, LOGA_, inp(F, 7) + (size_t)l * 256, (float*)WSB(WS_U), (float*)WSB(WS_D), (float*)WSB(WS_OI), (bf16*)WSB(WS_QT), (bf16*)WSB(WS_SC),
                         inp(F, 4) + (size_t)l * DECB * 4 * 8192, outp(F) + OG_S + (size_t)l * DECB * 4 * 8192);
#endif
            ;
        GRID_BAR();
        for (int eg = blockIdx.x; eg < 256; eg += grid_n())
#ifndef SKIP_G2
            gla::g2_group(F.lds + RING_OFF, eg, (const float*)WSB(WS_U), (const float*)WSB(WS_D), (bf16*)WSB(WS_SC), outp(F) + OG_P + (size_t)l * 4 * 8192);
#endif
            ;
        GRID_BAR();
        att::attn_setup(F.lds + RING_OFF, inp(F, 17), inp(F, 9) + (size_t)l * 256, l);
        for (int it = 0;; ++it) {
            volatile LAS int* slot = (volatile LAS int*)(F.lds + MISC_OFF) + 16 + (it & 1);
            if (threadIdx.x == 0) *slot = (int)__hip_atomic_fetch_add((unsigned*)(CTL_ + CW_QUEUE + 64 * l), 1u, __ATOMIC_RELAXED, __HIP_MEMORY_SCOPE_AGENT);
            __syncthreads();
            const int idx = __builtin_amdgcn_readfirstlane(*slot);
            if (idx >= 64 + 512 + NCHUNK * 4) break;
            if (idx < 64) { const int b = idx >> 2, h = idx & 3;
                const float* kc = inp(F, 2) + ((size_t)(l * DECB + b) * PAST) * 512 + h * 128; const float* vc = inp(F, 3) + ((size_t)(l * DECB + b) * PAST) * 512 + h * 128;
                const float* kn = outp(F) + OK_S + ((size_t)(l * DECB + b) * 64) * 512 + h * 128; const float* vn = outp(F) + OV_S + ((size_t)(l * DECB + b) * 64) * 512 + h * 128;
#ifndef SKIP_AS
                att::attn_unit_sample(F.lds + RING_OFF, kc, vc, kn, vn, ACT_ + (size_t)(SEQ + 64 * b) * NIN + 1792 + h * 128, MIX_ + (size_t)(SEQ + 64 * b) * DM + 512 + h * 128,
                                      PAST, h, inp(F, 10) + (size_t)l * 128);
#endif
            } else if (idx < 576) { const int i = idx - 64, u = 127 - (i >> 2), h = i & 3;
#ifndef SKIP_AP
                att::attn_unit<false>(F.lds + RING_OFF, ACT_ + 2304 + h * 128, ACT_ + 2816 + h * 128, nullptr, nullptr, ACT_ + (size_t)(128 * u) * NIN + 1792 + h * 128,
                                      MIX_ + (size_t)(128 * u) * DM + 512 + h * 128, 2 * u + 2, 128 * u, h, inp(F, 10) + (size_t)l * 128);
#endif
            } else { const int i = idx - 576;
#ifndef SKIP_G3
                gla::g3_unit((LAS float*)(F.lds + RING_OFF + att::OFF_G3), i >> 2, i & 3, ACT_, (const float*)WSB(WS_OI), (const bf16*)WSB(WS_QT), (const bf16*)WSB(WS_SC), inp(F, 8) + (size_t)l * 128, MIX_);
#endif
            }
        }
        GRID_BAR();
#ifndef SKIP_OUT
        { pg8::Gemm g{MIX_, (const bf16*)(WL_ + WO_OUT), M, DM, DM}; pg8::StaticOrder S; S.init(M, DM, grid_n(), (int)blockIdx.x);
          pg8::EpiRes E{SRCP_, SRCS_, X_};
          pg8::gemm_phase<pg8::EpiRes, pg8::StaticOrder, true, true>(F.lds + RING_OFF, g, S, E); }
#endif
        GRID_BAR();
        norm_rows_bf16(F, X_, X_ + (size_t)SEQ * DM, inp(F, 13) + (size_t)l * DM, XN_);
        GRID_BAR();
#ifndef SKIP_F1
        { pg8::Gemm g{XN_, (const bf16*)(WL_ + WO_F1), M, NF1, DM}; pg8::StaticOrder S; S.init(M, NF1, grid_n(), (int)blockIdx.x);
          pg8::EpiSwi E{HB_, DFF};
          pg8::gemm_phase<pg8::EpiSwi, pg8::StaticOrder, true, true>(F.lds + RING_OFF, g, S, E); }
#endif
        GRID_BAR();
#ifndef SKIP_F2
        { pg8::Gemm g{HB_, (const bf16*)(WL_ + WO_F2), M, DM, DFF}; pg8::StaticOrder S; S.init(M, DM, grid_n(), (int)blockIdx.x);
          pg8::EpiRes E{X_, X_ + (size_t)SEQ * DM, X_};
          pg8::gemm_phase<pg8::EpiRes, pg8::StaticOrder, true, true>(F.lds + RING_OFF, g, S, E); }
#endif
        GRID_BAR();
    }
    norm_rows_f32(F, X_, inp(F, 16), outp(F) + OY);
}

extern "C" void kernel_launch(void* const* d_in, const int* in_sizes, int n_in, void* d_out, int out_size, void* d_ws, size_t ws_size, hipStream_t stream) {
    static int grid = 0;
    if (grid == 0) {
        if (n_in != 18 || (size_t)out_size != OUT_TOTAL || ws_size < WS_END) { fprintf(stderr, "kernel_launch: shape mismatch n_in %d out %d ws %zu\n", n_in, out_size, ws_size); grid = -1; return; }
        int dev = 0, cus = 0, per_cu = 0;
        if (hipGetDevice(&dev) != hipSuccess || hipDeviceGetAttribute(&cus, hipDeviceAttributeMultiprocessorCount, dev) != hipSuccess) { grid = -1; return; }
        if (hipFuncSetAttribute((const void*)hymba_fwd, hipFuncAttributeMaxDynamicSharedMemorySize, LDS_BYTES) != hipSuccess) { fprintf(stderr, "kernel_launch: hipFuncSetAttribute failed\n"); grid = -1; return; }
        if (hipOccupancyMaxActiveBlocksPerMultiprocessor(&per_cu, (const void*)hymba_fwd, NWAVES * 64, LDS_BYTES) != hipSuccess || per_cu < 1)
            fprintf(stderr, "kernel_launch: occupancy query reports %d\n", per_cu);
        (void)hipGetLastError();
        grid = cus;
    }
    if (grid < 0) return;
    if (hipMemsetAsync((char*)d_ws + WS_CTL, 0, CTL_ZERO_BYTES, stream) != hipSuccess) return;
    Args a{};
    for (int i = 0; i < 18; ++i) a.in[i] = (const float*)d_in[i];
    a.out = (float*)d_out; a.ws = (unsigned char*)d_ws;
    hipLaunchKernelGGL(hymba_fwd, dim3(grid), dim3(NWAVES * 64), LDS_BYTES, stream, a);
    const hipError_t le = hipPeekAtLastError();
    if (le != hipSuccess) fprintf(stderr, "kernel_launch: launch failed: %s\n", hipGetErrorName(le));
}
```

Measured before the change: 5.466 ms.

## Fold RMSNorm into GEMM epilogues and split decode rows into mini-GEMMs

```diff
diff --git a/kernel.hip b/kernel.hip
--- a/kernel.hip
+++ b/kernel.hip
@@ -33,6 +33,11 @@
 __device__ __forceinline__ float silu_f(float v) { return v * __builtin_amdgcn_rcpf(1.f + __expf(-v)); }
 __device__ __forceinline__ float logsig_f(float z) { return fminf(z, 0.f) - log1pf(__expf(-fabsf(z))); }
 
+__device__ __forceinline__ float row_rstd(const float* rsq, int row) {
+    const f32x4* p = (const f32x4*)(rsq + (size_t)row * 16); const f32x4 a = p[0], b = p[1], c = p[2], d = p[3];
+    const float s = ((a[0] + a[1]) + (a[2] + a[3])) + ((b[0] + b[1]) + (b[2] + b[3])) + (((c[0] + c[1]) + (c[2] + c[3])) + ((d[0] + d[1]) + (d[2] + d[3])));
+    return 1.f / sqrtf(s * (1.f / 1024.f) + 1e-6f);
+}
 constexpr int IN_N = 3328;
 constexpr int PROMPT_ROWS = 16384;
 
@@ -40,7 +45,8 @@
     static constexpr bool PERM = true, AFTER_DRAIN = false;
     unsigned char* ws; float* out; int layer;
     size_t act_off, loga_off;
-    __device__ __forceinline__ void operator()(const f32x4 (&acc)[2][2][4][2], const Unit& u, int wr, int wc, int fr, int fq) const {
+    const PG8_LAS float* rstd;
+    __device__ __forceinline__ void operator()(const f32x4 (&acc)[2][2][4][2], const Unit& u, int wr, int wc, int fr, int fq, int ui) const {
         const int row0 = u.pm * BM + wr * 64 + fr; const int pn = u.pn; const int cl0 = wc * 32 + 8 * fq;
         float* fo = nullptr; int fld = 512;
         if (pn == 2) { fo = (float*)(ws + loga_off) + (size_t)row0 * 256 + cl0; fld = 256; }
@@ -52,8 +58,9 @@
         for (int ai = 0; ai < 2; ++ai)
 #pragma unroll
             for (int m = 0; m < 4; ++m) { const size_t ro = (size_t)(ai * HALF + m * 16);
-#pragma unroll
-                for (int bj = 0; bj < 2; ++bj) { f32x4 v0 = acc[ai][bj][m][0], v1 = acc[ai][bj][m][1];
+                const float rs = rstd[ui * BM + wr * 64 + fr + ai * HALF + m * 16];
+#pragma unroll
+                for (int bj = 0; bj < 2; ++bj) { f32x4 v0 = acc[ai][bj][m][0] * rs, v1 = acc[ai][bj][m][1] * rs;
                     u32x4 w; w.x = cvt_pk_bf16(v0[0], v0[1]); w.y = cvt_pk_bf16(v0[2], v0[3]); w.z = cvt_pk_bf16(v1[0], v1[1]); w.w = cvt_pk_bf16(v1[2], v1[3]);
                     *(u32x4*)(ab + ro * IN_N + bj * HALF) = w;
                     if (fo) { *(f32x4*)(fo + ro * fld + bj * HALF) = v0; *(f32x4*)(fo + ro * fld + bj * HALF + 4) = v1; } } }
@@ -62,13 +69,14 @@
 
 struct EpiSwi {
     static constexpr bool PERM = true, AFTER_DRAIN = false;
-    bf16_t* H; int ldh;
-    __device__ __forceinline__ void operator()(const f32x4 (&acc)[2][2][4][2], const Unit& u, int wr, int wc, int fr, int fq) const {
+    bf16_t* H; int ldh; const PG8_LAS float* rstd;
+    __device__ __forceinline__ void operator()(const f32x4 (&acc)[2][2][4][2], const Unit& u, int wr, int wc, int fr, int fq, int ui) const {
         const int row0 = u.pm * BM + wr * 64 + fr; bf16_t* hb = H + (size_t)row0 * ldh + u.pn * HALF + wc * 32 + 8 * fq;
 #pragma unroll
         for (int ai = 0; ai < 2; ++ai)
 #pragma unroll
-            for (int m = 0; m < 4; ++m) { const f32x4 g0 = acc[ai][0][m][0], g1 = acc[ai][0][m][1], u0 = acc[ai][1][m][0], u1 = acc[ai][1][m][1];
+            for (int m = 0; m < 4; ++m) { const float rs = rstd[ui * BM + wr * 64 + fr + ai * HALF + m * 16];
+                const f32x4 g0 = acc[ai][0][m][0] * rs, g1 = acc[ai][0][m][1] * rs, u0 = acc[ai][1][m][0] * rs, u1 = acc[ai][1][m][1] * rs;
                 u32x4 w; w.x = cvt_pk_bf16(silu_f(g0[0]) * u0[0], silu_f(g0[1]) * u0[1]); w.y = cvt_pk_bf16(silu_f(g0[2]) * u0[2], silu_f(g0[3]) * u0[3]);
                 w.z = cvt_pk_bf16(silu_f(g1[0]) * u1[0], silu_f(g1[1]) * u1[1]); w.w = cvt_pk_bf16(silu_f(g1[2]) * u1[2], silu_f(g1[3]) * u1[3]);
                 *(u32x4*)(hb + (size_t)(ai * HALF + m * 16) * ldh) = w; }
@@ -77,20 +85,26 @@
 
 struct EpiRes {
     static constexpr bool PERM = true, AFTER_DRAIN = false;
-    const float* srcp; const float* srcs; float* dst;
-    __device__ __forceinline__ void operator()(const f32x4 (&acc)[2][2][4][2], const Unit& u, int wr, int wc, int fr, int fq) const {
+    const float* srcp; const float* srcs; float* dst; bf16_t* xb; float* rowsq;
+    __device__ __forceinline__ void operator()(const f32x4 (&acc)[2][2][4][2], const Unit& u, int wr, int wc, int fr, int fq, int ui) const {
         const int row0 = u.pm * BM + wr * 64 + fr; const int c0 = u.pn * BM + wc * 32 + 8 * fq;
         const bool samp = (u.pm >= PROMPT_ROWS / BM);
         const float* sb = (samp ? srcs + (size_t)(row0 - PROMPT_ROWS) * 1024 : srcp + (size_t)row0 * 1024) + c0;
-        float* db = dst + (size_t)row0 * 1024 + c0;
+        float* db = dst + (size_t)row0 * 1024 + c0; bf16_t* xbb = xb + (size_t)row0 * 1024 + c0;
 #pragma unroll
         for (int ai = 0; ai < 2; ++ai)
 #pragma unroll
-            for (int m = 0; m < 4; ++m) { const size_t ro = (size_t)(ai * HALF + m * 16) * 1024;
+            for (int m = 0; m < 4; ++m) { const size_t ro = (size_t)(ai * HALF + m * 16) * 1024; float sq = 0.f;
 #pragma unroll
                 for (int bj = 0; bj < 2; ++bj) { const f32x4 s0 = *(const f32x4*)(sb + ro + bj * HALF), s1 = *(const f32x4*)(sb + ro + bj * HALF + 4);
-                    *(f32x4*)(db + ro + bj * HALF) = s0 + acc[ai][bj][m][0]; *(f32x4*)(db + ro + bj * HALF + 4) = s1 + acc[ai][bj][m][1]; }
-                asm volatile("" ::: "memory"); }
+                    const f32x4 v0 = s0 + acc[ai][bj][m][0], v1 = s1 + acc[ai][bj][m][1];
+                    *(f32x4*)(db + ro + bj * HALF) = v0; *(f32x4*)(db + ro + bj * HALF + 4) = v1;
+                    sq += (v0[0] * v0[0] + v0[1] * v0[1]) + (v0[2] * v0[2] + v0[3] * v0[3]) + (v1[0] * v1[0] + v1[1] * v1[1]) + (v1[2] * v1[2] + v1[3] * v1[3]);
+                    u32x4 w; w.x = cvt_pk_bf16(v0[0], v0[1]); w.y = cvt_pk_bf16(v0[2], v0[3]); w.z = cvt_pk_bf16(v1[0], v1[1]); w.w = cvt_pk_bf16(v1[2], v1[3]);
+                    *(u32x4*)(xbb + ro + bj * HALF) = w; }
+                sq += __shfl_xor(sq, 16); sq += __shfl_xor(sq, 32);
+                if (fq == 0) rowsq[(size_t)(row0 + ai * HALF + m * 16) * 16 + u.pn * 4 + wc] = sq;
+                if (m & 1) asm volatile("" ::: "memory"); }
     }
 };
 template <class Epi, class Sched, bool ALIGN_EPI = false, bool SP2 = false>
@@ -184,7 +198,7 @@
             }
         }
         if constexpr (ALIGN_EPI) { if (wr == 0) PG8_BAR; }
-        if constexpr (!Epi::AFTER_DRAIN) { E(acc, cur, wr, wc, fr, fq); S.done(cur); }
+        if constexpr (!Epi::AFTER_DRAIN) { E(acc, cur, wr, wc, fr, fq, ui); S.done(cur); }
         if (!has_next) break;
 #pragma unroll
         for (int a = 0; a < 2; ++a)
@@ -240,10 +254,11 @@
 constexpr size_t WS_SC = 497 * MiB;
 constexpr size_t WS_OI = 529 * MiB;
 constexpr size_t WS_QT = 563 * MiB;
-constexpr size_t WS_END = 576 * MiB;
+constexpr size_t WS_RSQ = 576 * MiB;
+constexpr size_t WS_END = 588 * MiB;
 static_assert(WS_X + (size_t)M * DM * 4 <= WS_XN && WS_XN + (size_t)M * DM * 2 <= WS_ACT && WS_ACT + (size_t)M * NIN * 2 <= WS_MIX && WS_MIX + (size_t)M * DM * 2 <= WS_H &&
               WS_H + (size_t)M * DFF * 2 <= WS_LOGA && WS_LOGA + (size_t)M * 256 * 4 <= WS_U && WS_U + (size_t)NCHUNK * 4 * 64 * 128 * 4 <= WS_D && WS_D + (size_t)NCHUNK * 4 * 64 * 4 <= WS_SC &&
-              WS_SC + (size_t)NPCH * 4 * 64 * 128 * 4 <= WS_OI && WS_OI + (size_t)M * 512 * 4 <= WS_QT && WS_QT + (size_t)M * 256 * 2 <= WS_END, "d_ws map");
+              WS_SC + (size_t)NPCH * 4 * 64 * 128 * 4 <= WS_OI && WS_OI + (size_t)M * 512 * 4 <= WS_QT && WS_QT + (size_t)M * 256 * 2 <= WS_RSQ && WS_RSQ + (size_t)9 * M * 64 <= WS_END, "d_ws map");
 constexpr int CW_TMO = 0, CW_CODE = 1;
 constexpr int CW_BAR = 4096;
 constexpr int CW_QUEUE = 16384;
@@ -356,19 +371,20 @@
         *(GAS v4u*)(WT + (size_t)(dstrow0 + n) * K + k0 + 8 * c) = o; }
     LDS_WAIT(); asm volatile("" ::: "memory");
 }
-__device__ __forceinline__ void tr_item(const float* W, int ld, int K, int srccol0, bf16* WT, int dstrow0, int k0, LAS float* scr, int lane) {
+__device__ __forceinline__ void tr_item(const float* W, int ld, int K, int srccol0, bf16* WT, int dstrow0, int k0, LAS float* scr, int lane, const float* gk) {
+#pragma unroll 16
+    for (int i = 0; i < 32; ++i) { const int kk = 2 * i + (lane >> 5); float v = W[(size_t)(k0 + kk) * ld + srccol0 + (lane & 31)]; if (gk) v *= gk[k0 + kk]; scr[kk * 33 + (lane & 31)] = v; }
+    tr_store(scr, WT, K, dstrow0, k0, lane);
+}
+__device__ __forceinline__ void tr_item_z(const float* Win, const float* a2, int n0z, bf16* WT, int k0, LAS float* scr, int lane, const float* gk) {
+    float av[16];
+#pragma unroll
+    for (int r = 0; r < 16; ++r) av[r] = a2[r * 256 + n0z + (lane & 31)];
 #pragma unroll 8
-    for (int i = 0; i < 32; ++i) { const int kk = 2 * i + (lane >> 5); scr[kk * 33 + (lane & 31)] = W[(size_t)(k0 + kk) * ld + srccol0 + (lane & 31)]; }
-    tr_store(scr, WT, K, dstrow0, k0, lane);
-}
-__device__ __forceinline__ void tr_item_z(const float* Win, const float* a2, int n0z, bf16* WT, int k0, LAS float* scr, int lane) {
-    float av[16];
-#pragma unroll
-    for (int r = 0; r < 16; ++r) av[r] = a2[r * 256 + n0z + (lane & 31)];
     for (int i = 0; i < 32; ++i) { const int kk = 2 * i + (lane >> 5); const float* wr_ = Win + (size_t)(k0 + kk) * WIN_ORIG + 1536; float s = 0.f;
 #pragma unroll
         for (int r = 0; r < 16; ++r) s = fmaf(wr_[r], av[r], s);
-        scr[kk * 33 + (lane & 31)] = s; }
+        scr[kk * 33 + (lane & 31)] = s * gk[k0 + kk]; }
     tr_store(scr, WT, DM, 512 + n0z, k0, lane);
 }
 
@@ -391,35 +407,33 @@
         const int l = it / I_L; int r = it % I_L;
         unsigned char* wl = wsp(F) + WS_W + (size_t)l * W_LAYER;
         if (r < I_IN) { const int kb = r / 104, nb = r % 104, n0 = 32 * nb; const float* W = inp(F, 5) + (size_t)l * DM * WIN_ORIG;
-            if (n0 >= 512 && n0 < 768) tr_item_z(W, inp(F, 6) + (size_t)l * 16 * 256, n0 - 512, (bf16*)(wl + WO_IN), 64 * kb, scr, lane_);
-            else { const int src = n0 < 512 ? n0 : (n0 < 1792 ? n0 - 256 : n0 - 240); tr_item(W, WIN_ORIG, DM, src, (bf16*)(wl + WO_IN), n0, 64 * kb, scr, lane_); }
+            if (n0 >= 512 && n0 < 768) tr_item_z(W, inp(F, 6) + (size_t)l * 16 * 256, n0 - 512, (bf16*)(wl + WO_IN), 64 * kb, scr, lane_, inp(F, 12) + (size_t)l * DM);
+            else { const int src = n0 < 512 ? n0 : (n0 < 1792 ? n0 - 256 : n0 - 240); tr_item(W, WIN_ORIG, DM, src, (bf16*)(wl + WO_IN), n0, 64 * kb, scr, lane_, inp(F, 12) + (size_t)l * DM); }
             continue; }
         r -= I_IN;
-        if (r < I_OUT) { const int kb = r / 32, nb = r % 32; tr_item(inp(F, 11) + (size_t)l * DM * DM, DM, DM, 32 * nb, (bf16*)(wl + WO_OUT), 32 * nb, 64 * kb, scr, lane_); continue; }
+        if (r < I_OUT) { const int kb = r / 32, nb = r % 32; tr_item(inp(F, 11) + (size_t)l * DM * DM, DM, DM, 32 * nb, (bf16*)(wl + WO_OUT), 32 * nb, 64 * kb, scr, lane_, nullptr); continue; }
         r -= I_OUT;
         if (r < I_F1) { const int kb = r / 176, nb = r % 176, n0 = 32 * nb, pn = n0 >> 8, j = n0 & 255; const int src = j < 128 ? 128 * pn + j : DFF + 128 * pn + (j - 128);
-            tr_item(inp(F, 14) + (size_t)l * DM * NF1, NF1, DM, src, (bf16*)(wl + WO_F1), n0, 64 * kb, scr, lane_); continue; }
+            tr_item(inp(F, 14) + (size_t)l * DM * NF1, NF1, DM, src, (bf16*)(wl + WO_F1), n0, 64 * kb, scr, lane_, inp(F, 13) + (size_t)l * DM); continue; }
         r -= I_F1;
-        { const int kb = r / 32, nb = r % 32; tr_item(inp(F, 15) + (size_t)l * DFF * DM, DM, DFF, 32 * nb, (bf16*)(wl + WO_F2), 32 * nb, 64 * kb, scr, lane_); }
-    }
-}
-
-__device__ __forceinline__ void norm_rows_bf16(Frame& F, const float* srcp, const float* srcs, const float* g, bf16* XN) {
+        { const int kb = r / 32, nb = r % 32; tr_item(inp(F, 15) + (size_t)l * DFF * DM, DM, DFF, 32 * nb, (bf16*)(wl + WO_F2), 32 * nb, 64 * kb, scr, lane_, nullptr); }
+    }
+}
+
+__device__ __forceinline__ void rows_to_bf16_sq(Frame& F, const float* srcp, const float* srcs, bf16* XB, float* rowsq) {
     const int tid_ = fresh_tid(), lane_ = tid_ & 63, wave_ = __builtin_amdgcn_readfirstlane(tid_ >> 6);
     const int gw = vcu_id() * NWAVES + wave_, NGW = grid_n() * NWAVES;
-    f32x4 gv[4];
-#pragma unroll
-    for (int j = 0; j < 4; ++j) gv[j] = ((const GAS f32x4*)g)[lane_ + 64 * j];
     for (int m = gw; m < M; m += NGW) {
         const float* xrow = m < SEQ ? srcp + (size_t)m * DM : srcs + (size_t)(m - SEQ) * DM;
         const GAS f32x4* xr = (const GAS f32x4*)xrow + lane_;
         f32x4 v[4]; float s = 0.f;
 #pragma unroll
         for (int j = 0; j < 4; ++j) { v[j] = xr[64 * j]; s += (v[j].x * v[j].x + v[j].y * v[j].y) + (v[j].z * v[j].z + v[j].w * v[j].w); }
-        const float rstd = 1.f / sqrtf(wave_sum(s) * (1.f / DM) + RMS_EPS);
-        GAS unsigned long long* o8 = (GAS unsigned long long*)(XN + (size_t)m * DM) + lane_;
-#pragma unroll
-        for (int j = 0; j < 4; ++j) { const f32x4 y = v[j] * rstd * gv[j]; o8[64 * j] = (unsigned long long)pk2(y.x, y.y) | ((unsigned long long)pk2(y.z, y.w) << 32); }
+        s = wave_sum(s);
+        GAS unsigned long long* o8 = (GAS unsigned long long*)(XB + (size_t)m * DM) + lane_;
+#pragma unroll
+        for (int j = 0; j < 4; ++j) o8[64 * j] = (unsigned long long)pk2(v[j].x, v[j].y) | ((unsigned long long)pk2(v[j].z, v[j].w) << 32);
+        if (lane_ < 16) rowsq[(size_t)m * 16 + lane_] = lane_ == 0 ? s : 0.f;
     }
 }
 __device__ __forceinline__ void norm_rows_f32(Frame& F, const float* src, const float* g, float* out) {
@@ -438,6 +452,14 @@
 #pragma unroll
         for (int j = 0; j < 4; ++j) o[64 * j] = v[j] * rstd * gv[j];
     }
+}
+
+constexpr int RSTD_OFF = MISC_OFF + 512;
+static_assert(RSTD_OFF + 8 * 256 * 4 <= LDS_BYTES, "rstd table");
+__device__ __forceinline__ void rstd_prepass(Frame& F, const pg8::StaticOrder& S, const float* rsq) {
+    const int tid_ = fresh_tid(); LAS float* tab = (LAS float*)(F.lds + RSTD_OFF);
+    for (int idx = tid_; idx < 8 * 256; idx += NWAVES * 64) { pg8::Unit u; if (!S.next(idx >> 8, u)) break; tab[idx] = pg8::row_rstd(rsq, u.pm * 256 + (idx & 255)); }
+    __syncthreads();
 }
 
 namespace att {
@@ -445,7 +467,9 @@
 typedef unsigned u32x4 __attribute__((ext_vector_type(4)));
 constexpr float SCALE = 0.125f, THR = 8.f;
 constexpr int SHM_V = 16384, SHM_K = 16384;
-constexpr int OFF_V = 0, OFF_K = 2 * SHM_V, OFF_WS = 65536, OFF_TAB = OFF_WS + 2048, TAB_N = 384, OFF_LAM = OFF_TAB + 4 * TAB_N * 4, OFF_G3 = OFF_LAM + 256, OFF_QL = OFF_G3 + 1024, OFF_END = OFF_QL + 8 * 4096;
+constexpr int OFF_V = 0, OFF_K = 2 * SHM_V;
+constexpr int RK = 0, RV = 3 * SHM_K;
+constexpr int OFF_WS = 6 * SHM_K, OFF_TAB = OFF_WS + 2048, TAB_N = 384, OFF_LAM = OFF_TAB + 4 * TAB_N * 4, OFF_G3 = OFF_LAM + 256, OFF_END = OFF_G3 + 1024;
 static_assert(OFF_END <= RING_BYTES, "attention LDS map");
 #define KSWZ(row, colB) ((row) * 256 + ((colB) ^ (((row) & 7) << 4)))
 #define SBAR() __builtin_amdgcn_sched_barrier(0)
@@ -510,13 +534,13 @@
 __device__ __forceinline__ int v_st(int k, int c) { const int kk = (k & ~0xC) | ((k & 4) << 1) | ((k & 8) >> 1); return ((kk >> 3) * 4 + (c >> 5)) * 512 + ((kk & 7) * 32 + (c & 31)) * 2; }
 __device__ __forceinline__ int v_rd_base(int lane) { return ((lane & 3) << 3) | (((lane >> 2) & 3) << 6) | (((lane >> 4) & 1) << 5) | (((lane >> 5) & 1) << 8); }
 constexpr int v_rd_off(int d0, int ks, int half) { return d0 * 512 + ks * 4096 + half * 2048; }
-template <int OFF> __device__ __forceinline__ s16x4 tr_read(int vb) {
-  s16x4 r; asm volatile("ds_read_b64_tr_b16 %0, %1 offset:%2" : "=&v"(r) : "v"(vb), "i"(OFF) : "memory"); return r;
-}
-template <int D0> __device__ __forceinline__ void pv_one(f32x16& od, int vb, bf16x8 pa0, bf16x8 pa1, bf16x8 pa2, bf16x8 pa3) {
+typedef short v4i16_t __attribute__((ext_vector_type(4)));
+template <int OFF> __device__ __forceinline__ s16x4 tr_read(const LAS char* vb) {
+  return __builtin_bit_cast(s16x4, __builtin_amdgcn_ds_read_tr16_b64_v4i16((LAS v4i16_t*)(vb + OFF)));
+}
+template <int D0> __device__ __forceinline__ void pv_one(f32x16& od, const LAS char* vb, bf16x8 pa0, bf16x8 pa1, bf16x8 pa2, bf16x8 pa3) {
   const s16x4 l0 = tr_read<v_rd_off(D0, 0, 0)>(vb), h0 = tr_read<v_rd_off(D0, 0, 1)>(vb), l1 = tr_read<v_rd_off(D0, 1, 0)>(vb), h1 = tr_read<v_rd_off(D0, 1, 1)>(vb);
   const s16x4 l2 = tr_read<v_rd_off(D0, 2, 0)>(vb), h2 = tr_read<v_rd_off(D0, 2, 1)>(vb), l3 = tr_read<v_rd_off(D0, 3, 0)>(vb), h3 = tr_read<v_rd_off(D0, 3, 1)>(vb);
-  asm volatile("s_waitcnt lgkmcnt(0)" ::: "memory"); SBAR();
 #define PK(L, H) (bf16x8){L[0], L[1], L[2], L[3], H[0], H[1], H[2], H[3]}
   od = __builtin_amdgcn_mfma_f32_32x32x16_bf16(pa0, PK(l0, h0), od, 0, 0, 0);
   od = __builtin_amdgcn_mfma_f32_32x32x16_bf16(pa1, PK(l1, h1), od, 0, 0, 0);
@@ -524,7 +548,7 @@
   od = __builtin_amdgcn_mfma_f32_32x32x16_bf16(pa3, PK(l3, h3), od, 0, 0, 0);
 #undef PK
 }
-__device__ __forceinline__ void pv_d0(f32x16* o, int vb, bf16x8 pa0, bf16x8 pa1, bf16x8 pa2, bf16x8 pa3) {
+__device__ __forceinline__ void pv_d0(f32x16* o, const LAS char* vb, bf16x8 pa0, bf16x8 pa1, bf16x8 pa2, bf16x8 pa3) {
   pv_one<0>(o[0], vb, pa0, pa1, pa2, pa3); pv_one<1>(o[1], vb, pa0, pa1, pa2, pa3); pv_one<2>(o[2], vb, pa0, pa1, pa2, pa3); pv_one<3>(o[3], vb, pa0, pa1, pa2, pa3);
 }
 
@@ -546,66 +570,67 @@
   __syncthreads();
 }
 
-template <bool SAMPLE>
-__device__ __forceinline__ void attn_unit(LAS unsigned char* lds, const void* Kg_, const void* Vg_, const void* Kl_, const void* Vl_, const bf16* Qrow0, bf16* Orow0,
-                                          int NT, int qpos0, int h, const float* gnorm) {
-  using St = Stage<SAMPLE>; using E = typename St::E;
-  constexpr int LDK = SAMPLE ? 512 : 3328;
-  const E* Kg = (const E*)Kg_; const E* Vg = (const E*)Vg_; const E* Kl = (const E*)Kl_; const E* Vl = (const E*)Vl_;
+
+__device__ __forceinline__ void glds16(const void* gsrc, unsigned lds_dst) { unsigned keep;
+  asm volatile("s_mov_b32 %0, m0\n\ts_mov_b32 m0, %2\n\ts_nop 0\n\tglobal_load_lds_dwordx4 %1, off\n\ts_mov_b32 m0, %0" : "=&s"(keep) : "v"(gsrc), "s"(lds_dst) : "memory"); }
+__device__ __forceinline__ void attn_unit_prompt(LAS unsigned char* lds, const bf16* Kg, const bf16* Vg, const bf16* Qrow0, bf16* Orow0, int NT, int qpos0, int h, const float* gnorm) {
+  constexpr int LDK = 3328;
   const int tid = fresh_tid(), wid = __builtin_amdgcn_readfirstlane(tid >> 6), lane = tid & 63, r32 = lane & 31, hi = lane >> 5;
-  const int g = SAMPLE ? (wid & 1) : (wid >> 2), rb = SAMPLE ? ((wid >> 1) & 1) : (wid & 3); const bool live = SAMPLE ? (wid < 4) : true;
-  LAS char* V_lds = (LAS char*)lds + OFF_V; LAS char* K_lds = (LAS char*)lds + OFF_K;
+  const int g = wid >> 2, rb = wid & 3;
+  LAS char* K_lds = (LAS char*)lds + RK; LAS char* V_lds = (LAS char*)lds + RV;
   LAS float* wsf = (LAS float*)(lds + OFF_WS) + wid * 64; LAS float* li_l = wsf; LAS float* al_l = wsf + 32;
   const LAS float* tab = (const LAS float*)(lds + OFF_TAB) + h * TAB_N;
   float m_reg = -1e30f, l_reg = 0; f32x16 o[4] = {}; bf16x8 qr[4];
   const bf16* Qw = Qrow0 + (size_t)(rb * 32 + r32) * 3328 + g * 64 + hi * 8;
-  const LAS char* ql = (const LAS char*)lds + OFF_QL + wid * 4096 + lane * 16;
-#pragma unroll
-  for (int d0 = 0; d0 < 4; ++d0) { qr[d0] = *reinterpret_cast<const bf16x8*>(Qw + d0 * 16); if constexpr (SAMPLE) *(LAS bf16x8*)((LAS char*)lds + OFF_QL + wid * 4096 + lane * 16 + d0 * 1024) = qr[d0]; }
+#pragma unroll
+  for (int d0 = 0; d0 < 4; ++d0) qr[d0] = *reinterpret_cast<const bf16x8*>(Qw + d0 * 16);
   const int qpos = qpos0 + rb * 32 + r32;
-  const int sr = tid >> 4, sc = (tid & 15) * 8, vst0 = v_st(sr, sc), vst1 = v_st(32 + sr, sc);
-  const int vb0 = (int)(unsigned)(uintptr_t)V_lds + v_rd_base(lane);
-  constexpr int SD = SAMPLE ? 1 : 2;
-  struct { typename St::T vs0, vs1, ks0, ks1; } sr_[SD];
-#define KT_(t) (SAMPLE ? ((t) < 64 ? Kg + (size_t)(t) * 64 * LDK : Kl) : Kg + (size_t)(t) * 64 * LDK)
-#define VT_(t) (SAMPLE ? ((t) < 64 ? Vg + (size_t)(t) * 64 * LDK : Vl) : Vg + (size_t)(t) * 64 * LDK)
-#define SLOAD(i, t) do { const E* kb_ = KT_(t); const E* vb_ = VT_(t); sr_[i].vs0 = St::ld8(vb_ + (size_t)sr * LDK + sc); sr_[i].vs1 = St::ld8(vb_ + (size_t)(32 + sr) * LDK + sc); \
-    sr_[i].ks0 = St::ld8(kb_ + (size_t)sr * LDK + sc); sr_[i].ks1 = St::ld8(kb_ + (size_t)(32 + sr) * LDK + sc); } while (0)
-#define SWRITE(b, i) do { *(LAS bf16x8*)(V_lds + (b) * SHM_V + vst0) = St::tobf(sr_[i].vs0); *(LAS bf16x8*)(V_lds + (b) * SHM_V + vst1) = St::tobf(sr_[i].vs1); const int kc = sc * 2; \
-    *(LAS bf16x8*)(K_lds + (b) * SHM_K + KSWZ(sr, kc)) = St::tobf(sr_[i].ks0); *(LAS bf16x8*)(K_lds + (b) * SHM_K + KSWZ(32 + sr, kc)) = St::tobf(sr_[i].ks1); } while (0)
-#define SWAIT() do { if constexpr (SD == 1) asm volatile("s_waitcnt vmcnt(0)" ::: "memory"); else asm volatile("s_waitcnt vmcnt(4)" ::: "memory"); } while (0)
+  unsigned kso[2], vso[2];
+#pragma unroll
+  for (int p = 0; p < 2; ++p) { const int row = 8 * wid + 4 * p + (lane >> 4); kso[p] = (unsigned)(row * LDK * 2 + (((lane & 15) ^ (row & 7)) << 4));
+    const int kk = wid * 8 + ((lane & 31) >> 2), k = (kk & ~0xC) | ((kk & 4) << 1) | ((kk & 8) >> 1), c = (2 * p + (lane >> 5)) * 32 + (lane & 3) * 8; vso[p] = (unsigned)((k * LDK + c) * 2); }
+  const int pw = wid * 2048; const unsigned kl0 = (unsigned)(uintptr_t)K_lds, vl0 = (unsigned)(uintptr_t)V_lds;
+#define DMA_K(t, so) do { const char* kb_ = (const char*)(Kg + (size_t)(t) * 64 * LDK); _Pragma("unroll") for (int p_ = 0; p_ < 2; ++p_) \
+    glds16(kb_ + kso[p_], (unsigned)__builtin_amdgcn_readfirstlane((int)(kl0 + (unsigned)((so) + pw + p_ * 1024)))); } while (0)
+#define DMA_V(t, so) do { const char* vb_ = (const char*)(Vg + (size_t)(t) * 64 * LDK); _Pragma("unroll") for (int p_ = 0; p_ < 2; ++p_) \
+    glds16(vb_ + vso[p_], (unsigned)__builtin_amdgcn_readfirstlane((int)(vl0 + (unsigned)((so) + pw + p_ * 1024)))); } while (0)
+#define WAITBAR(j) do { if ((j) + 2 < NT) asm volatile("s_waitcnt vmcnt(4)\n\ts_barrier" ::: "memory"); else asm volatile("s_waitcnt vmcnt(0)\n\ts_barrier" ::: "memory"); } while (0)
 #define RESC(a) do { if (__any((a) < 1.f)) { if (hi == 0) al_l[r32] = (a); asm volatile("s_waitcnt lgkmcnt(0)" ::: "memory"); \
     _Pragma("unroll") for (int d = 0; d < 4; ++d) _Pragma("unroll") for (int r = 0; r < 16; ++r) o[d][r] *= al_l[crow(r, hi)]; } } while (0)
-#define BIASMASK(P0, P1, j) do { if ((j) >= NT - 4) { const bool msk_ = SAMPLE ? ((j) == NT - 1) : ((j) == NT - 1 && rb < 2); \
+#define BIASMASK(P0, P1, j) do { if ((j) >= NT - 4) { const bool msk_ = ((j) == NT - 1 && rb < 2); \
     if (msk_) { _Pragma("unroll") for (int r = 0; r < 16; ++r) { P0[r] = -1e30f; P1[r] = -1e30f; } } \
     else { const int base_ = 64 * (j) - qpos + 255 + 4 * hi; \
       _Pragma("unroll") for (int r = 0; r < 16; ++r) { const int i0_ = base_ + (r & 3) + 8 * (r >> 2); P0[r] += tab[i0_]; P1[r] += tab[i0_ + 32]; } } } } while (0)
+#define ROT() do { const int t_ = s0; s0 = s1; s1 = s2; s2 = t_; } while (0)
+  const LAS char* vrd = V_lds + v_rd_base(lane);
   f32x16 pA0, pA1, pB0, pB1; float mnA, mnB, alA = 1.f, alB = 1.f; bf16x8 pa0, pa1, pa2, pa3;
-  constexpr int SE = 0, SO = SD - 1;
-  SLOAD(SE, 0); asm volatile("s_waitcnt vmcnt(0)" ::: "memory"); SWRITE(0, SE); __syncthreads();
-  if (live) { qkt<SAMPLE>(pA0, pA1, K_lds, qr, ql, r32, hi, g); BIASMASK(pA0, pA1, 0); partialSM(pA0, pA1, m_reg, mnA, alA); }
-  SLOAD(SO, 1); if constexpr (SD == 2) { if (2 < NT) SLOAD(SE, 2); }
-  SWAIT(); SWRITE(1, SO); __syncthreads();
+  int s0 = 2 * SHM_K, s1 = 0, s2 = SHM_K;
+  asm volatile("s_waitcnt vmcnt(0)" ::: "memory");
+  DMA_K(0, 0); DMA_K(1, SHM_K); DMA_V(0, 0);
+  WAITBAR(0); DMA_K(2, s0); DMA_V(1, s2);
+  qkt<false>(pA0, pA1, K_lds + s1, qr, nullptr, r32, hi, g); BIASMASK(pA0, pA1, 0); partialSM(pA0, pA1, m_reg, mnA, alA);
+  ROT();
   for (int j = 1; j + 1 < NT; j += 2) {
-    SBAR(); if (live) { qkt<SAMPLE>(pB0, pB1, K_lds + SHM_K, qr, ql, r32, hi, g); finishSM(pA0, pA1, alA, l_reg, pa0, pa1, pa2, pa3); } SBAR();
-    SLOAD(SO, j + SD); SBAR();
-    if (live) { pv_d0(o, vb0, pa0, pa1, pa2, pa3); BIASMASK(pB0, pB1, j); partialSM(pB0, pB1, m_reg, mnB, alB); }
-    __syncthreads(); SWAIT(); SWRITE(0, SE);
-    if (live) RESC(alB);
-    __syncthreads();
-    SBAR(); if (live) { qkt<SAMPLE>(pA0, pA1, K_lds, qr, ql, r32, hi, g); finishSM(pB0, pB1, alB, l_reg, pa0, pa1, pa2, pa3); } SBAR();
-    if (SD == 1 || j + 3 < NT) SLOAD(SE, j + 1 + SD);
-    SBAR();
-    if (live) { pv_d0(o, vb0 + SHM_V, pa0, pa1, pa2, pa3); BIASMASK(pA0, pA1, j + 1); partialSM(pA0, pA1, m_reg, mnA, alA); }
-    __syncthreads(); SWAIT(); SWRITE(1, SO);
-    if (live) RESC(alA);
-    __syncthreads();
+    WAITBAR(j); if (j + 2 < NT) DMA_K(j + 2, s0); DMA_V(j + 1, s2);
+    qkt<false>(pB0, pB1, K_lds + s1, qr, nullptr, r32, hi, g); finishSM(pA0, pA1, alA, l_reg, pa0, pa1, pa2, pa3);
+    pv_d0(o, vrd + s0, pa0, pa1, pa2, pa3); BIASMASK(pB0, pB1, j); partialSM(pB0, pB1, m_reg, mnB, alB); RESC(alB);
+    ROT();
+    WAITBAR(j + 1); if (j + 3 < NT) DMA_K(j + 3, s0); if (j + 2 < NT) DMA_V(j + 2, s2);
+    qkt<false>(pA0, pA1, K_lds + s1, qr, nullptr, r32, hi, g); finishSM(pB0, pB1, alB, l_reg, pa0, pa1, pa2, pa3);
+    pv_d0(o, vrd + s0, pa0, pa1, pa2, pa3); BIASMASK(pA0, pA1, j + 1); partialSM(pA0, pA1, m_reg, mnA, alA); RESC(alA);
+    ROT();
   }
-  SBAR();
-  if (live) { qkt<SAMPLE>(pB0, pB1, K_lds + SHM_K, qr, ql, r32, hi, g); finishSM(pA0, pA1, alA, l_reg, pa0, pa1, pa2, pa3); SBAR();
-    pv_d0(o, vb0, pa0, pa1, pa2, pa3); BIASMASK(pB0, pB1, NT - 1); partialSM(pB0, pB1, m_reg, mnB, alB); }
-  __syncthreads();
-  if (live) { RESC(alB); finishSM(pB0, pB1, alB, l_reg, pa0, pa1, pa2, pa3); SBAR(); pv_d0(o, vb0 + SHM_V, pa0, pa1, pa2, pa3); }
+  WAITBAR(NT - 1);
+  qkt<false>(pB0, pB1, K_lds + s1, qr, nullptr, r32, hi, g); finishSM(pA0, pA1, alA, l_reg, pa0, pa1, pa2, pa3);
+  pv_d0(o, vrd + s0, pa0, pa1, pa2, pa3); BIASMASK(pB0, pB1, NT - 1); partialSM(pB0, pB1, m_reg, mnB, alB); RESC(alB);
+  finishSM(pB0, pB1, alB, l_reg, pa0, pa1, pa2, pa3);
+  pv_d0(o, vrd + s1, pa0, pa1, pa2, pa3);
+#undef DMA_K
+#undef DMA_V
+#undef WAITBAR
+#undef RESC
+#undef BIASMASK
+#undef ROT
   if (hi == 0) li_l[r32] = l_reg;
   asm volatile("s_waitcnt lgkmcnt(0)" ::: "memory");
   float rli[16];
@@ -613,14 +638,14 @@
   for (int r = 0; r < 16; ++r) rli[r] = __builtin_amdgcn_rcpf(li_l[crow(r, hi)]);
   __syncthreads();
   LAS float* X = (LAS float*)lds + rb * 4096 + lane;
-  if (live && g == 1) {
+  if (g == 1) {
 #pragma unroll
     for (int r = 0; r < 16; ++r)
 #pragma unroll
       for (int d0 = 0; d0 < 4; ++d0) X[(r * 4 + d0) * 64] = o[d0][r] * rli[r];
   }
   __syncthreads();
-  if (live && g == 0) {
+  if (g == 0) {
     const float lam = ((const LAS float*)(lds + OFF_LAM))[0], osc = ((const LAS float*)(lds + OFF_LAM))[1];
     float ss[16];
 #pragma unroll
@@ -641,13 +666,6 @@
       for (int d0 = 0; d0 < 4; ++d0) Ow[(size_t)orow * 1024 + d0 * 32] = (bf16)f2bf(o[d0][r] * ss[r] * gn[d0]); }
   }
   __syncthreads();
-#undef KT_
-#undef VT_
-#undef SLOAD
-#undef SWRITE
-#undef SWAIT
-#undef RESC
-#undef BIASMASK
 }
 
 __device__ __forceinline__ void attn_unit_sample(LAS unsigned char* lds, const float* Kg, const float* Vg, const float* Kl, const float* Vl, const bf16* Qrow0, bf16* Orow0,
@@ -664,7 +682,7 @@
   for (int d0 = 0; d0 < 4; ++d0) qr[d0] = *reinterpret_cast<const bf16x8*>(Qw + d0 * 16);
   const int qpos = qpos0 + rb * 32 + r32;
   const int sr = tid >> 4, sc = (tid & 15) * 8, vst0 = v_st(sr, sc), vst1 = v_st(32 + sr, sc);
-  const int vb0 = (int)(unsigned)(uintptr_t)V_lds + v_rd_base(lane);
+  const LAS char* vb0 = V_lds + v_rd_base(lane);
   typename St::T vs0, vs1, ks0, ks1;
 #define SLOAD1(t) do { const float* kb_ = (t) < 64 ? Kg + (size_t)(t) * 64 * LDK : Kl; const float* vb_ = (t) < 64 ? Vg + (size_t)(t) * 64 * LDK : Vl; \
     vs0 = St::ld8(vb_ + (size_t)sr * LDK + sc); vs1 = St::ld8(vb_ + (size_t)(32 + sr) * LDK + sc); ks0 = St::ld8(kb_ + (size_t)sr * LDK + sc); ks1 = St::ld8(kb_ + (size_t)(32 + sr) * LDK + sc); } while (0)
@@ -738,27 +756,38 @@
 constexpr int L_TOT = 0, L_DL = 2048, L_QT = 4096, L_KT = L_QT + 64 * P72 * 2, L_KDT = L_KT + 64 * P72 * 2, L_A = L_KDT + 64 * P72 * 2, L_VT = L_A + 64 * P72 * 2, L_END = L_VT + 128 * P72 * 2;
 static_assert(L_END <= RING_BYTES, "gla LDS map");
 __device__ __forceinline__ int crow(int r, int hi) { return (r & 3) + 8 * (r >> 2) + 4 * hi; }
-__device__ __forceinline__ float logsig(float z) { return fminf(z, 0.f) - log1pf(__expf(-fabsf(z))); }
+__device__ __forceinline__ float logsig(float z) { return fminf(z, 0.f) - __logf(1.f + __expf(-fabsf(z))); }
 __device__ __forceinline__ bf16x8 ldsfrag(const LAS unsigned char* img, int row, int k0) { return *(const LAS bf16x8*)(img + (row * P72 + k0) * 2); }
 
-__device__ __forceinline__ void g1_unit(LAS unsigned char* lds, int c, int h, int layer, const bf16* ACT, const float* LOGA, const float* balpha  ,
+#define G1IN_DECL(p) float p##z[8]; unsigned p##qk[8]; bf16x8 p##v0, p##v1; float p##bal
+#define G1IN_ARGS(p) p##z, p##qk, p##v0, p##v1, p##bal
+__device__ __forceinline__ void g1_load(float (&z)[8], unsigned (&qk)[8], bf16x8& v0, bf16x8& v1, float& bal, int c, int h, const bf16* ACT, const float* LOGA, const float* balpha) {
+    const int tid = fresh_tid(), lane = tid & 63, t0 = 8 * (tid >> 6), row0 = 64 * c;
+    bal = balpha[h * 64 + lane];
+#pragma unroll
+    for (int i = 0; i < 8; ++i) z[i] = LOGA[(size_t)(row0 + t0 + i) * 256 + h * 64 + lane];
+#pragma unroll
+    for (int i = 0; i < 8; ++i) { const bf16* ap = ACT + (size_t)(row0 + t0 + i) * NIN + h * 64 + lane; qk[i] = (unsigned)ap[0] | ((unsigned)ap[256] << 16); }
+    { const int s = tid >> 4, jc = (tid & 15) * 8; v0 = *(const bf16x8*)(ACT + (size_t)(row0 + s) * NIN + 768 + h * 128 + jc); v1 = *(const bf16x8*)(ACT + (size_t)(row0 + 32 + s) * NIN + 768 + h * 128 + jc); }
+}
+__device__ __forceinline__ void g1_unit(LAS unsigned char* lds, const float (&inz)[8], const unsigned (&inqk)[8], const bf16x8& inv0, const bf16x8& inv1, const float& inbal, int c, int h, int layer,
                                         float* UT, float* Dw, float* OI, bf16* QT, bf16* SCT, const float* state_in  , float* state_out  ) {
     const int tid = fresh_tid(), wid = __builtin_amdgcn_readfirstlane(tid >> 6), lane = tid & 63, r = lane & 31, hh = lane >> 5;
     const int row0 = 64 * c;
     LAS float* TOT = (LAS float*)(lds + L_TOT); LAS float* DL = (LAS float*)(lds + L_DL);
     LAS unsigned char* Qi = lds + L_QT; LAS unsigned char* Ki = lds + L_KT; LAS unsigned char* KDi = lds + L_KDT; LAS unsigned char* Ai = lds + L_A; LAS unsigned char* Vi = lds + L_VT;
     { const int d = lane, tg = wid, t0 = 8 * tg;
-      const float bal = balpha[h * 64 + d];
+      const float bal = inbal;
       float cs[8]; float run = 0.f;
 #pragma unroll
-      for (int i = 0; i < 8; ++i) { const float z = LOGA[(size_t)(row0 + t0 + i) * 256 + h * 64 + d] + bal; run += logsig(z) * 0.0625f; cs[i] = run; }
+      for (int i = 0; i < 8; ++i) { const float z = inz[i] + bal; run += logsig(z) * 0.0625f; cs[i] = run; }
       float qv[8], kv[8];
 #pragma unroll
-      for (int i = 0; i < 8; ++i) { const bf16* ap = ACT + (size_t)(row0 + t0 + i) * NIN + h * 64 + d; qv[i] = bf2f(ap[0]); kv[i] = bf2f(ap[256]); }
+      for (int i = 0; i < 8; ++i) { qv[i] = bf2f((unsigned short)(inqk[i] & 0xffffu)); kv[i] = bf2f((unsigned short)(inqk[i] >> 16)); }
       TOT[tg * 64 + d] = run;
 #pragma unroll
       for (int k = 0; k < 2; ++k) { const int ci = tid + 512 * k, s = ci >> 4, jc = (ci & 15) * 8;
-        const bf16x8 v = *(const bf16x8*)(ACT + (size_t)(row0 + s) * NIN + 768 + h * 128 + jc);
+        const bf16x8 v = k ? inv1 : inv0;
 #pragma unroll
         for (int e = 0; e < 8; ++e) *(LAS short*)(Vi + ((jc + e) * P72 + s) * 2) = v[e]; }
       __syncthreads();
@@ -826,14 +855,14 @@
     const size_t ustride = 4 * 128 * 64, dstride = 4 * 64;
     const float* up = UT + ((size_t)h * 128 + j) * 64 + d + (size_t)(64 * seg) * ustride; const float* dp = Dw + h * 64 + d + (size_t)(64 * seg) * dstride;
     float P = 1.f, L = 0.f;
-#pragma unroll 8
+#pragma unroll 32
     for (int cc = 0; cc < 64; ++cc) { const float Dv = dp[(size_t)cc * dstride], Uv = up[(size_t)cc * ustride]; L = fmaf(Dv, L, Uv); P *= Dv; }
     PL[(seg * 128 + el) * 2] = P; PL[(seg * 128 + el) * 2 + 1] = L;
     __syncthreads();
     float S = 0.f;
     for (int s2 = 0; s2 < seg; ++s2) S = fmaf(PL[(s2 * 128 + el) * 2], S, PL[(s2 * 128 + el) * 2 + 1]);
     bf16* sp = SCT + ((size_t)h * 128 + j) * 64 + d + (size_t)(64 * seg) * ustride;
-#pragma unroll 8
+#pragma unroll 32
     for (int cc = 0; cc < 64; ++cc) { const float Dv = dp[(size_t)cc * dstride], Uv = up[(size_t)cc * ustride]; sp[(size_t)cc * ustride] = (bf16)f2bf(S); S = fmaf(Dv, S, Uv); }
     if (seg == 3) gout[((size_t)h * 64 + d) * 128 + j] = S;
     __syncthreads();
@@ -865,6 +894,55 @@
 #pragma unroll
       for (int e = 0; e < 4; ++e) { const float sg = gv[e] / (1.f + __expf(-gv[e])); y[e] = acc[4 * q + e] * rstd * gn[e] * sg; }
       *(v2u*)(mp + 8 * q) = (v2u){pk2(y[0], y[1]), pk2(y[2], y[3])}; }
+    __syncthreads();
+}
+}
+
+namespace mini {
+__device__ __forceinline__ int crow(int r, int hi) { return (r & 3) + 8 * (r >> 2) + 4 * hi; }
+template <int K>
+__device__ __forceinline__ void piece(LAS unsigned char* lds, int p, const bf16* A  , const bf16* Bt, const float* src  , float* dst  , bf16* xb  , float* rowsq  ) {
+    const int tid = fresh_tid(), wid = __builtin_amdgcn_readfirstlane(tid >> 6), lane = tid & 63, r = lane & 31, hh = lane >> 5;
+    const int r0 = (p >> 4) * 64, c0 = (p & 15) * 64;
+    constexpr int KW = K / 8, NS = KW / 16;
+    static_assert(KW % 16 == 0, "K / 8 must be a multiple of 16");
+    const bf16* ap = A + (size_t)(r0 + r) * K + wid * KW + 8 * hh; const bf16* bp = Bt + (size_t)(c0 + r) * K + wid * KW + 8 * hh;
+    f32x16 acc[2][2] = {};
+    constexpr int U = (NS % 11 == 0) ? 11 : 8;
+    static_assert(NS % U == 0, "batching");
+    for (int kb = 0; kb < NS; kb += U) {
+        bf16x8 a0[U], a1[U], b0[U], b1[U];
+#pragma unroll
+        for (int u = 0; u < U; ++u) { a0[u] = *(const bf16x8*)(ap + (kb + u) * 16); a1[u] = *(const bf16x8*)(ap + (size_t)32 * K + (kb + u) * 16);
+                                      b0[u] = *(const bf16x8*)(bp + (kb + u) * 16); b1[u] = *(const bf16x8*)(bp + (size_t)32 * K + (kb + u) * 16); }
+#pragma unroll
+        for (int u = 0; u < U; ++u) {
+            acc[0][0] = __builtin_amdgcn_mfma_f32_32x32x16_bf16(a0[u], b0[u], acc[0][0], 0, 0, 0); acc[0][1] = __builtin_amdgcn_mfma_f32_32x32x16_bf16(a0[u], b1[u], acc[0][1], 0, 0, 0);
+            acc[1][0] = __builtin_amdgcn_mfma_f32_32x32x16_bf16(a1[u], b0[u], acc[1][0], 0, 0, 0); acc[1][1] = __builtin_amdgcn_mfma_f32_32x32x16_bf16(a1[u], b1[u], acc[1][1], 0, 0, 0); }
+    }
+    LAS float* P = (LAS float*)lds;
+#pragma unroll
+    for (int i = 0; i < 2; ++i)
+#pragma unroll
+        for (int j = 0; j < 2; ++j)
+#pragma unroll
+            for (int q = 0; q < 16; ++q) P[(((wid * 2 + i) * 2 + j) * 16 + q) * 64 + lane] = acc[i][j][q];
+    __syncthreads();
+    float vv[8];
+#pragma unroll
+    for (int q = 0; q < 8; ++q) { const int e = tid + 512 * q;
+        float s = 0.f;
+#pragma unroll
+        for (int w = 0; w < 8; ++w) s += P[w * 4096 + e];
+        const int ln = e & 63, reg = (e >> 6) & 15, j = (e >> 10) & 1, i = e >> 11;
+        const int row = r0 + 32 * i + crow(reg, ln >> 5), col = c0 + 32 * j + (ln & 31);
+        const float v = src[(size_t)row * 1024 + col] + s;
+        dst[(size_t)row * 1024 + col] = v; xb[(size_t)row * 1024 + col] = (bf16)f2bf(v); vv[q] = v; }
+#pragma unroll
+    for (int q = 0; q < 8; ++q) { if (q & 2) continue;
+        float sq = vv[q] * vv[q] + vv[q + 2] * vv[q + 2]; sq += __shfl_xor(sq, 1); sq += __shfl_xor(sq, 2); sq += __shfl_xor(sq, 4); sq += __shfl_xor(sq, 8); sq += __shfl_xor(sq, 16);
+        const int e = tid + 512 * q, ln = e & 63, reg = (e >> 6) & 15, i = e >> 11; const int row = r0 + 32 * i + crow(reg, ln >> 5);
+        if ((ln & 31) == 0) rowsq[(size_t)row * 16 + (p & 15)] = sq; }
     __syncthreads();
 }
 }
@@ -895,27 +973,44 @@
 #ifndef SKIP_P0
     p0_prologue(F);
 #endif
+    rows_to_bf16_sq(F, inp(F, 0), inp(F, 1), XN_, (float*)WSB(WS_RSQ));
     GRID_BAR();
 
     for (int l = 0; l < DEPTH; ++l) {
 #define WL_ (WSB(WS_W) + (size_t)l * W_LAYER)
 #define SRCP_ (l == 0 ? inp(F, 0) : (const float*)X_)
 #define SRCS_ (l == 0 ? inp(F, 1) : (const float*)X_ + (size_t)SEQ * DM)
-        norm_rows_bf16(F, SRCP_, SRCS_, inp(F, 12) + (size_t)l * DM, XN_);
-        GRID_BAR();
 #ifndef SKIP_IN
         { pg8::Gemm g{XN_, (const bf16*)(WL_ + WO_IN), M, NIN, DM}; pg8::StaticOrder S; S.init(M, NIN, grid_n(), (int)blockIdx.x);
-          pg8::EpiIn E{wsp(F), outp(F), l, WS_ACT, WS_LOGA};
-          pg8::gemm_phase<pg8::EpiIn, pg8::StaticOrder, true, true>(F.lds + RING_OFF, g, S, E); }
+          rstd_prepass(F, S, (const float*)WSB(WS_RSQ) + (size_t)(2 * l) * M * 16);
+          pg8::EpiIn E{wsp(F), outp(F), l, WS_ACT, WS_LOGA, (const LAS float*)(F.lds + RSTD_OFF)};
+          pg8::gemm_phase<pg8::EpiIn, pg8::StaticOrder, true, true>(F.lds + RING_OFF, g, S, E);
+#if defined(PROBE_DUP_GEMM) || defined(PROBE_DUP_IN)
+          __syncthreads(); pg8::gemm_phase<pg8::EpiIn, pg8::StaticOrder, true, true>(F.lds + RING_OFF, g, S, E);
+#endif
+        }
 #endif
         GRID_BAR();
-        for (int u = blockIdx.x; u < NCHUNK * 4; u += grid_n())
 #ifndef SKIP_G1
-            gla::g1_unit(F.lds + RING_OFF, u >> 2, u & 3, l, ACT_, LOGA_, inp(F, 7) + (size_t)l * 256, (float*)WSB(WS_U), (float*)WSB(WS_D), (float*)WSB(WS_OI), (bf16*)WSB(WS_QT), (bf16*)WSB(WS_SC),
-                         inp(F, 4) + (size_t)l * DECB * 4 * 8192, outp(F) + OG_S + (size_t)l * DECB * 4 * 8192);
-#endif
-            ;
+        { G1IN_DECL(gA); G1IN_DECL(gB); const int G_ = grid_n(); int u = blockIdx.x; constexpr int NU = NCHUNK * 4;
+#define G1_LOAD(gx, uu) gla::g1_load(G1IN_ARGS(gx), (uu) >> 2, (uu) & 3, ACT_, LOGA_, inp(F, 7) + (size_t)l * 256)
+#define G1_RUN(gx, uu) gla::g1_unit(F.lds + RING_OFF, G1IN_ARGS(gx), (uu) >> 2, (uu) & 3, l, (float*)WSB(WS_U), (float*)WSB(WS_D), (float*)WSB(WS_OI), (bf16*)WSB(WS_QT), (bf16*)WSB(WS_SC), \
+                         inp(F, 4) + (size_t)l * DECB * 4 * 8192, outp(F) + OG_S + (size_t)l * DECB * 4 * 8192)
+#define CLAMPU(x) ((x) < NU ? (x) : NU - 1)
+          G1_LOAD(gA, CLAMPU(u));
+          for (; u < NU; u += 2 * G_) {
+            G1_LOAD(gB, CLAMPU(u + G_));
+            G1_RUN(gA, u);
+            if (u + G_ < NU) { G1_LOAD(gA, CLAMPU(u + 2 * G_)); G1_RUN(gB, u + G_); } }
+#undef CLAMPU
+#undef G1_LOAD
+#undef G1_RUN
+        }
+#endif
         GRID_BAR();
+#ifdef PROBE_DUP_GLA
+        for (int rep_ = 0; rep_ < 2; ++rep_)
+#endif
         for (int eg = blockIdx.x; eg < 256; eg += grid_n())
 #ifndef SKIP_G2
             gla::g2_group(F.lds + RING_OFF, eg, (const float*)WSB(WS_U), (const float*)WSB(WS_D), (bf16*)WSB(WS_SC), outp(F) + OG_P + (size_t)l * 4 * 8192);
@@ -923,9 +1018,15 @@
             ;
         GRID_BAR();
         att::attn_setup(F.lds + RING_OFF, inp(F, 17), inp(F, 9) + (size_t)l * 256, l);
+#ifdef PROBE_DUP_ATT
+        for (int rep = 0; rep < 2; ++rep)
+#else
+        const int rep = 0;
+#endif
         for (int it = 0;; ++it) {
+            if (it == 0) __syncthreads();
             volatile LAS int* slot = (volatile LAS int*)(F.lds + MISC_OFF) + 16 + (it & 1);
-            if (threadIdx.x == 0) *slot = (int)__hip_atomic_fetch_add((unsigned*)(CTL_ + CW_QUEUE + 64 * l), 1u, __ATOMIC_RELAXED, __HIP_MEMORY_SCOPE_AGENT);
+            if (threadIdx.x == 0) *slot = (int)__hip_atomic_fetch_add((unsigned*)(CTL_ + CW_QUEUE + 64 * (l + 4 * rep)), 1u, __ATOMIC_RELAXED, __HIP_MEMORY_SCOPE_AGENT);
             __syncthreads();
             const int idx = __builtin_amdgcn_readfirstlane(*slot);
             if (idx >= 64 + 512 + NCHUNK * 4) break;
@@ -938,7 +1039,7 @@
 #endif
             } else if (idx < 576) { const int i = idx - 64, u = 127 - (i >> 2), h = i & 3;
 #ifndef SKIP_AP
-                att::attn_unit<false>(F.lds + RING_OFF, ACT_ + 2304 + h * 128, ACT_ + 2816 + h * 128, nullptr, nullptr, ACT_ + (size_t)(128 * u) * NIN + 1792 + h * 128,
+                att::attn_unit_prompt(F.lds + RING_OFF, ACT_ + 2304 + h * 128, ACT_ + 2816 + h * 128, ACT_ + (size_t)(128 * u) * NIN + 1792 + h * 128,
                                       MIX_ + (size_t)(128 * u) * DM + 512 + h * 128, 2 * u + 2, 128 * u, h, inp(F, 10) + (size_t)l * 128);
 #endif
             } else { const int i = idx - 576;
@@ -949,23 +1050,40 @@
         }
         GRID_BAR();
 #ifndef SKIP_OUT
-        { pg8::Gemm g{MIX_, (const bf16*)(WL_ + WO_OUT), M, DM, DM}; pg8::StaticOrder S; S.init(M, DM, grid_n(), (int)blockIdx.x);
-          pg8::EpiRes E{SRCP_, SRCS_, X_};
-          pg8::gemm_phase<pg8::EpiRes, pg8::StaticOrder, true, true>(F.lds + RING_OFF, g, S, E); }
-#endif
-        GRID_BAR();
-        norm_rows_bf16(F, X_, X_ + (size_t)SEQ * DM, inp(F, 13) + (size_t)l * DM, XN_);
+        { pg8::Gemm g{MIX_, (const bf16*)(WL_ + WO_OUT), SEQ, DM, DM}; pg8::StaticOrder S; S.init(SEQ, DM, grid_n(), (int)blockIdx.x);
+          pg8::EpiRes E{SRCP_, SRCS_, X_, XN_, (float*)WSB(WS_RSQ) + (size_t)(1 + 2 * l) * M * 16};
+          pg8::gemm_phase<pg8::EpiRes, pg8::StaticOrder, true, true>(F.lds + RING_OFF, g, S, E);
+#ifdef PROBE_DUP_GEMM
+          __syncthreads(); pg8::EpiRes E2{SRCP_, SRCS_, (float*)WSB(WS_H), XN_, (float*)WSB(WS_OI)}; pg8::gemm_phase<pg8::EpiRes, pg8::StaticOrder, true, true>(F.lds + RING_OFF, g, S, E2);
+#endif
+          __syncthreads();
+          for (int p = blockIdx.x; p < 256; p += grid_n())
+              mini::piece<DM>(F.lds + RING_OFF, p, MIX_ + (size_t)SEQ * DM, (const bf16*)(WL_ + WO_OUT), SRCS_, X_ + (size_t)SEQ * DM, XN_ + (size_t)SEQ * DM, (float*)WSB(WS_RSQ) + ((size_t)(1 + 2 * l) * M + SEQ) * 16);
+        }
+#endif
         GRID_BAR();
 #ifndef SKIP_F1
         { pg8::Gemm g{XN_, (const bf16*)(WL_ + WO_F1), M, NF1, DM}; pg8::StaticOrder S; S.init(M, NF1, grid_n(), (int)blockIdx.x);
-          pg8::EpiSwi E{HB_, DFF};
-          pg8::gemm_phase<pg8::EpiSwi, pg8::StaticOrder, true, true>(F.lds + RING_OFF, g, S, E); }
+          rstd_prepass(F, S, (const float*)WSB(WS_RSQ) + (size_t)(1 + 2 * l) * M * 16);
+          pg8::EpiSwi E{HB_, DFF, (const LAS float*)(F.lds + RSTD_OFF)};
+          pg8::gemm_phase<pg8::EpiSwi, pg8::StaticOrder, true, true>(F.lds + RING_OFF, g, S, E);
+#if defined(PROBE_DUP_GEMM) || defined(PROBE_DUP_F1)
+          __syncthreads(); pg8::gemm_phase<pg8::EpiSwi, pg8::StaticOrder, true, true>(F.lds + RING_OFF, g, S, E);
+#endif
+        }
 #endif
         GRID_BAR();
 #ifndef SKIP_F2
-        { pg8::Gemm g{HB_, (const bf16*)(WL_ + WO_F2), M, DM, DFF}; pg8::StaticOrder S; S.init(M, DM, grid_n(), (int)blockIdx.x);
-          pg8::EpiRes E{X_, X_ + (size_t)SEQ * DM, X_};
-          pg8::gemm_phase<pg8::EpiRes, pg8::StaticOrder, true, true>(F.lds + RING_OFF, g, S, E); }
+        { pg8::Gemm g{HB_, (const bf16*)(WL_ + WO_F2), SEQ, DM, DFF}; pg8::StaticOrder S; S.init(SEQ, DM, grid_n(), (int)blockIdx.x);
+          pg8::EpiRes E{X_, X_ + (size_t)SEQ * DM, X_, XN_, (float*)WSB(WS_RSQ) + (size_t)(2 + 2 * l) * M * 16};
+#ifdef PROBE_DUP_GEMM
+          { pg8::EpiRes E2{X_, X_ + (size_t)SEQ * DM, (float*)WSB(WS_ACT), XN_, (float*)WSB(WS_OI)}; pg8::gemm_phase<pg8::EpiRes, pg8::StaticOrder, true, true>(F.lds + RING_OFF, g, S, E2); __syncthreads(); }
+#endif
+          pg8::gemm_phase<pg8::EpiRes, pg8::StaticOrder, true, true>(F.lds + RING_OFF, g, S, E);
+          __syncthreads();
+          for (int p = blockIdx.x; p < 256; p += grid_n())
+              mini::piece<DFF>(F.lds + RING_OFF, p, HB_ + (size_t)SEQ * DFF, (const bf16*)(WL_ + WO_F2), X_ + (size_t)SEQ * DM, X_ + (size_t)SEQ * DM, XN_ + (size_t)SEQ * DM, (float*)WSB(WS_RSQ) + ((size_t)(2 + 2 * l) * M + SEQ) * 16);
+        }
 #endif
         GRID_BAR();
     }
```

New measurement: 5.202 ms. 4.8% less time.
